# Performance work log

Measured on AMD Instinct MI355X. Metric: run time of the kernel, lower is better.

## Reference

```python
"""One inference step of a 1-layer hybrid streaming encoder (parallel gated Conformer-conv + forgetting-attention mixers, SwiGLU FFN).

Inputs:
  x_prompt   (BATCH, SEQ, D_MODEL)          first SEQ frames of BATCH new streams (positions 0..SEQ-1)
  x_sample   (DEC_BATCH, DEC_SEQ, D_MODEL)  next DEC_SEQ frames of DEC_BATCH running streams (positions PAST_LEN..)
  cache_k    (DEPTH, DEC_BATCH, PAST_LEN, N_HEADS, HEAD_DIM)  forgetting-attention keys of past frames
  cache_v    (DEPTH, DEC_BATCH, PAST_LEN, N_HEADS, HEAD_DIM)  forgetting-attention values of past frames
  cache_logf (DEPTH, DEC_BATCH, PAST_LEN, N_HEADS)            per-row, per-head log forget value log f[j]
  state_conv (DEPTH, DEC_BATCH, CONV_WIDTH-1, D_CONV)         last 30 GLU outputs (depthwise-conv input rows)
  followed by the weights (per-layer weights carry a leading DEPTH axis).

Returns the tuple
  (y_prompt    (BATCH, SEQ, D_MODEL),
   y_sample    (DEC_BATCH, DEC_SEQ, D_MODEL),
   k_prompt    (DEPTH, BATCH, SEQ, N_HEADS, HEAD_DIM),
   v_prompt    (DEPTH, BATCH, SEQ, N_HEADS, HEAD_DIM),
   logf_prompt (DEPTH, BATCH, SEQ, N_HEADS),
   conv_prompt (DEPTH, BATCH, CONV_WIDTH-1, D_CONV),
   k_sample    (DEPTH, DEC_BATCH, DEC_SEQ, N_HEADS, HEAD_DIM),
   v_sample    (DEPTH, DEC_BATCH, DEC_SEQ, N_HEADS, HEAD_DIM),
   logf_sample (DEPTH, DEC_BATCH, DEC_SEQ, N_HEADS),
   conv_sample (DEPTH, DEC_BATCH, CONV_WIDTH-1, D_CONV))
"""
import jax, jax.numpy as jnp
from jax import lax

D_MODEL = 1024
BATCH = 4
SEQ = 4096
DEPTH = 1
DEC_BATCH = 16
DEC_SEQ = 32
PAST_LEN = 4096

N_HEADS = 8
HEAD_DIM = 64
D_ATTN = N_HEADS * HEAD_DIM
D_CONV = D_MODEL // 2
CONV_WIDTH = 31
D_FF = ((8 * D_MODEL // 3 + 255) // 256) * 256
Q_BLOCK = 128
RMS_EPS = 1e-6
LN_EPS = 1e-5
NEG = -1e30
D_IN = 2 * D_CONV + 3 * D_ATTN + N_HEADS + 2 * D_MODEL


def rmsnorm(x, g):
    xf = x.astype(jnp.float32)
    y = xf * lax.rsqrt(jnp.mean(xf * xf, axis=-1, keepdims=True) + RMS_EPS)
    return (y * g.astype(jnp.float32)).astype(x.dtype)


def layernorm(x, g, b):
    xf = x.astype(jnp.float32)
    mu = jnp.mean(xf, axis=-1, keepdims=True)
    var = jnp.mean(jnp.square(xf - mu), axis=-1, keepdims=True)
    y = (xf - mu) * lax.rsqrt(var + LN_EPS)
    return (y * g.astype(jnp.float32) + b.astype(jnp.float32)).astype(x.dtype)


def depthwise_causal(xpad, w_dw, b_dw):
    out = lax.conv_general_dilated(
        xpad, w_dw[:, None, :].astype(xpad.dtype), window_strides=(1,), padding='VALID',
        dimension_numbers=('NWC', 'WIO', 'NWC'), feature_group_count=D_CONV)
    return out + b_dw.astype(out.dtype)


def fox_block(q, k, v, cq, ck, q_pos, k_pos):
    s = jnp.einsum('bqhd,bkhd->bhqk', q.astype(jnp.float32), k.astype(jnp.float32)) * (HEAD_DIM ** -0.5)
    decay = jnp.transpose(cq, (0, 2, 1))[:, :, :, None] - jnp.transpose(ck, (0, 2, 1))[:, :, None, :]
    mask = k_pos[None, :] <= q_pos[:, None]
    s = jnp.where(mask[None, None], s + decay, NEG)
    p = jax.nn.softmax(s, axis=-1)
    return jnp.einsum('bhqk,bkhd->bqhd', p, v.astype(jnp.float32)).astype(v.dtype)


def fox_prompt(q, k, v, logf):
    B, S = q.shape[0], q.shape[1]
    c = jnp.cumsum(logf, axis=1)
    pos = jnp.arange(S)
    nb = S // Q_BLOCK
    qb = jnp.transpose(q.reshape(B, nb, Q_BLOCK, N_HEADS, HEAD_DIM), (1, 0, 2, 3, 4))
    cb = jnp.transpose(c.reshape(B, nb, Q_BLOCK, N_HEADS), (1, 0, 2, 3))
    pb = pos.reshape(nb, Q_BLOCK)
    out = lax.map(lambda a: fox_block(a[0], k, v, a[1], c, a[2], pos), (qb, cb, pb))
    return jnp.transpose(out, (1, 0, 2, 3, 4)).reshape(B, S, N_HEADS, HEAD_DIM)


def fox_sample(q, k, v, logf, cache_k, cache_v, cache_logf):
    P, T = cache_k.shape[1], q.shape[1]
    kk = jnp.concatenate([cache_k.astype(k.dtype), k], axis=1)
    vv = jnp.concatenate([cache_v.astype(v.dtype), v], axis=1)
    c = jnp.cumsum(jnp.concatenate([cache_logf.astype(jnp.float32), logf], axis=1), axis=1)
    k_pos = jnp.arange(P + T)
    q_pos = P + jnp.arange(T)
    return fox_block(q, kk, vv, c[:, P:], c, q_pos, k_pos)


def layer(x, conv_hist, attend, norm_mix_g, w_in, b_f, w_dw, b_dw, ln_g, ln_b,
          w_conv_pw, w_attn_o, w_out, norm_ffn_g, w_gate, w_up, w_down):
    B, T, _ = x.shape
    u = rmsnorm(x, norm_mix_g) @ w_in
    o = 2 * D_CONV
    glu_in = u[..., :o]
    q = u[..., o:o + D_ATTN].reshape(B, T, N_HEADS, HEAD_DIM); o += D_ATTN
    k = u[..., o:o + D_ATTN].reshape(B, T, N_HEADS, HEAD_DIM); o += D_ATTN
    v = u[..., o:o + D_ATTN].reshape(B, T, N_HEADS, HEAD_DIM); o += D_ATTN
    f_logit = u[..., o:o + N_HEADS]; o += N_HEADS
    g_conv = u[..., o:o + D_MODEL]; o += D_MODEL
    g_attn = u[..., o:o + D_MODEL]
    logf = jax.nn.log_sigmoid(f_logit.astype(jnp.float32) + b_f.astype(jnp.float32))

    a, gl = jnp.split(glu_in, 2, axis=-1)
    cu = a * jax.nn.sigmoid(gl)
    cpad = jnp.concatenate([conv_hist.astype(cu.dtype), cu], axis=1)
    new_hist = cpad[:, -(CONV_WIDTH - 1):]
    cy = jax.nn.silu(layernorm(depthwise_causal(cpad, w_dw, b_dw), ln_g, ln_b)) @ w_conv_pw

    ao = attend(q, k, v, logf).reshape(B, T, D_ATTN) @ w_attn_o

    mixed = jax.nn.sigmoid(g_conv) * cy + jax.nn.sigmoid(g_attn) * ao
    h = x + mixed @ w_out

    z = rmsnorm(h, norm_ffn_g)
    h = h + (jax.nn.silu(z @ w_gate) * (z @ w_up)) @ w_down
    return h, k, v, logf.astype(x.dtype), new_hist


def setup_inputs(seed: int = 0) -> dict:
    key = jax.random.key(seed)
    ks = jax.random.split(key, 24)
    L = DEPTH

    def nrm(k, shape, scale):
        return jax.random.normal(k, shape, jnp.float32) * scale

    return {
        "x_prompt": nrm(ks[0], (BATCH, SEQ, D_MODEL), 1.0),
        "x_sample": nrm(ks[1], (DEC_BATCH, DEC_SEQ, D_MODEL), 1.0),
        "cache_k": nrm(ks[2], (L, DEC_BATCH, PAST_LEN, N_HEADS, HEAD_DIM), 1.0),
        "cache_v": nrm(ks[3], (L, DEC_BATCH, PAST_LEN, N_HEADS, HEAD_DIM), 1.0),
        "cache_logf": jax.nn.log_sigmoid(nrm(ks[4], (L, DEC_BATCH, PAST_LEN, N_HEADS), 1.0) + 3.0),
        "state_conv": nrm(ks[5], (L, DEC_BATCH, CONV_WIDTH - 1, D_CONV), 1.0),
        "norm_mix_g": 1.0 + nrm(ks[6], (L, D_MODEL), 0.02),
        "w_in": nrm(ks[7], (L, D_MODEL, D_IN), D_MODEL ** -0.5),
        "b_f": jax.random.uniform(ks[8], (L, N_HEADS), jnp.float32, 1.0, 5.0),
        "w_dw": nrm(ks[9], (L, CONV_WIDTH, D_CONV), CONV_WIDTH ** -0.5),
        "b_dw": nrm(ks[10], (L, D_CONV), 0.02),
        "ln_g": 1.0 + nrm(ks[11], (L, D_CONV), 0.02),
        "ln_b": nrm(ks[12], (L, D_CONV), 0.02),
        "w_conv_pw": nrm(ks[13], (L, D_CONV, D_MODEL), D_CONV ** -0.5),
        "w_attn_o": nrm(ks[14], (L, D_ATTN, D_MODEL), D_ATTN ** -0.5),
        "w_out": nrm(ks[15], (L, D_MODEL, D_MODEL), D_MODEL ** -0.5),
        "norm_ffn_g": 1.0 + nrm(ks[16], (L, D_MODEL), 0.02),
        "w_gate": nrm(ks[17], (L, D_MODEL, D_FF), D_MODEL ** -0.5),
        "w_up": nrm(ks[18], (L, D_MODEL, D_FF), D_MODEL ** -0.5),
        "w_down": nrm(ks[19], (L, D_FF, D_MODEL), D_FF ** -0.5),
        "final_norm_g": 1.0 + nrm(ks[20], (D_MODEL,), 0.02),
    }


def reference(x_prompt, x_sample, cache_k, cache_v, cache_logf, state_conv,
              norm_mix_g, w_in, b_f, w_dw, b_dw, ln_g, ln_b, w_conv_pw, w_attn_o, w_out,
              norm_ffn_g, w_gate, w_up, w_down, final_norm_g):
    hp, hs = x_prompt, x_sample
    kp_l, vp_l, fp_l, cp_l = [], [], [], []
    ks_l, vs_l, fs_l, cs_l = [], [], [], []
    for l in range(DEPTH):
        wts = (norm_mix_g[l], w_in[l], b_f[l], w_dw[l], b_dw[l], ln_g[l], ln_b[l],
               w_conv_pw[l], w_attn_o[l], w_out[l], norm_ffn_g[l], w_gate[l], w_up[l], w_down[l])
        zero_hist = jnp.zeros((hp.shape[0], CONV_WIDTH - 1, D_CONV), hp.dtype)
        hp, kp, vp, fp, cp = layer(hp, zero_hist, fox_prompt, *wts)
        ck, cv, cf = cache_k[l], cache_v[l], cache_logf[l]
        attend_s = lambda q, k, v, lf: fox_sample(q, k, v, lf, ck, cv, cf)
        hs, ksn, vsn, fsn, csn = layer(hs, state_conv[l], attend_s, *wts)
        kp_l.append(kp); vp_l.append(vp); fp_l.append(fp); cp_l.append(cp)
        ks_l.append(ksn); vs_l.append(vsn); fs_l.append(fsn); cs_l.append(csn)
    y_prompt = rmsnorm(hp, final_norm_g)
    y_sample = rmsnorm(hs, final_norm_g)
    return (y_prompt, y_sample,
            jnp.stack(kp_l), jnp.stack(vp_l), jnp.stack(fp_l), jnp.stack(cp_l),
            jnp.stack(ks_l), jnp.stack(vs_l), jnp.stack(fs_l), jnp.stack(cs_l))
```

## Files before the change

kernel.hip:

```cpp
#include <hip/hip_runtime.h>
#include <hip/hip_cooperative_groups.h>
#include <cstdio>
#include <cstdint>
#include <cmath>
namespace cg = cooperative_groups;
constexpr int DM = 1024, MP = 16384, MS = 512, MT = MP + MS, SEQ = 4096, NH = 8, HD = 64, DA = 512, DC = 512, CW = 31, DFF = 2816, DIN = 4616, PAST = 4096, DB = 16, DS = 32;
constexpr int NIN = 4608, NGU = 2 * DFF;
constexpr size_t OFF_Y = 0, OFF_KP = (size_t)MT * DM, OFF_VP = OFF_KP + (size_t)MP * DA, OFF_LFP = OFF_VP + (size_t)MP * DA, OFF_CVP = OFF_LFP + (size_t)MP * NH,
                 OFF_KS = OFF_CVP + (size_t)4 * 30 * DC, OFF_VS = OFF_KS + (size_t)MS * DA, OFF_LFS = OFF_VS + (size_t)MS * DA, OFF_CVS = OFF_LFS + (size_t)MS * NH, OUT_TOTAL = OFF_CVS + (size_t)DB * 30 * DC;
static_assert(OUT_TOTAL == 35045376, "output size");
constexpr float LOG2E = 1.4426950408889634f;
constexpr float QSCALE = 0.125f * LOG2E;
#define N_LAUNCHES 1
namespace pg8 {
#define PG8_LAS __attribute__((address_space(3)))
typedef unsigned short bf16_t;
typedef short bf16x8 __attribute__((ext_vector_type(8)));
typedef float f32x4 __attribute__((ext_vector_type(4)));
typedef unsigned u32x4 __attribute__((ext_vector_type(4)));
constexpr int BM = 256, BK = 64, HALF = 128, HTB = HALF * BK * 2  , STAGE_BYTES = 8 * HTB, NXCD = 8, WGM = 8;

__host__ __device__ __forceinline__ int lds_byte(int r, int c) { const int st = (r >> 4) * 2 + (c >> 5), rr = r & 15, cc = c & 31, ob = rr * 64 + cc * 2; return st * 1024 + (ob ^ (((ob >> 9) & 1) << 5)); }
__host__ __device__ __forceinline__ void stage_rc(int b, int& R, int& C) { const int st = b / 1024, sb = b % 1024, swz = sb ^ (((sb >> 9) & 1) << 5); R = (st >> 1) * 16 + swz / 64; C = (st & 1) * 32 + (swz % 64) / 2; }
__host__ __device__ __forceinline__ int perm32(int rho) { const int n = rho >> 4, i = rho & 15; return 8 * (i >> 2) + 4 * n + (i & 3); }

struct Unit { int pm, pn; };
struct Gemm { const bf16_t* A; const bf16_t* Bt; int M, N, K; };

struct StaticOrder {
    int nM, nN, nwg, G, c;
    __host__ __device__ void init(int M, int N, int G_, int c_) { nM = M / BM; nN = N / BM; nwg = nM * nN; G = G_; c = c_; }
    __host__ __device__ bool next(int i, Unit& u) const {
        const long L = (long)i * G + c; if (L >= nwg) return false;
        int wgid = (int)L; { const int q = nwg / NXCD, r = nwg % NXCD, xcd = wgid % NXCD, off = wgid / NXCD; wgid = (xcd < r ? xcd * (q + 1) : r * (q + 1) + (xcd - r) * q) + off; }
        const int nig = WGM * nN, gid = wgid / nig, fm = gid * WGM, gsz = (nM - fm) < WGM ? (nM - fm) : WGM;
        u.pm = fm + ((wgid % nig) % gsz); u.pn = (wgid % nig) / gsz; return true;
    }
    __device__ __forceinline__ void a_ready(const Unit&) const {}
    __device__ __forceinline__ void done(const Unit&) const {}
};

__device__ __forceinline__ unsigned cvt_pk_bf16(float lo, float hi) { unsigned r; asm volatile("v_cvt_pk_bf16_f32 %0, %1, %2" : "=v"(r) : "v"(lo), "v"(hi)); return r; }
typedef float f32x2 __attribute__((ext_vector_type(2)));
template <class Epi, class Sched, bool ALIGN_EPI = false, bool SP2 = false>
__device__ __forceinline__ void gemm_phase(PG8_LAS unsigned char* lds, const Gemm g, const Sched& S, const Epi& E) {
    const int tid = threadIdx.x, wid = __builtin_amdgcn_readfirstlane(tid >> 6), lane = tid & 63, wr = wid >> 2, wc = wid & 3, fr = lane & 15, fq = lane >> 4;
    const int K = g.K, nt = K / BK;
    unsigned voffA[2], voffB[2];
#pragma unroll
    for (int i = 0; i < 2; ++i) { int R, C; stage_rc(tid * 16 + i * 8192, R, C); const int Rb = Epi::PERM ? ((R & ~31) + perm32(R & 31)) : R;
        voffA[i] = (unsigned)(R * K + C) * 2u; voffB[i] = (unsigned)(Rb * K + C) * 2u; }
    const size_t kstep = (size_t)(BK * 2);
    const size_t hstep = (size_t)HALF * K * 2;
    const size_t tstep = 2 * hstep;
    const unsigned ldsw = (unsigned)wid * 1024u;
    const int aoff = lds_byte(wr * 64 + fr, fq * 8), boff = lds_byte(wc * 32 + fr, fq * 8);
#define PG8_SA(b, h) (((b) * 2 + (h)) * HTB)
#define PG8_SB(b, h) ((4 + (b) * 2 + (h)) * HTB)
#define PG8_STAGE(bufoff, gbase, voff) do { _Pragma("unroll") for (int _i = 0; _i < 2; ++_i) \
        __builtin_amdgcn_global_load_lds((const unsigned*)((const char*)(gbase) + (voff)[_i]), (PG8_LAS unsigned*)(lds + (bufoff) + ldsw + _i * 8192), 16, 0, 0); } while (0)
#define PG8_LDA(dst, b, h) do { _Pragma("unroll") for (int m = 0; m < 4; ++m) _Pragma("unroll") for (int k = 0; k < 2; ++k) dst[m][k] = *(const PG8_LAS bf16x8*)(lds + PG8_SA(b, h) + aoff + m * 2048 + k * 1024); } while (0)
#define PG8_LDB(dst, b, h) do { _Pragma("unroll") for (int n = 0; n < 2; ++n) _Pragma("unroll") for (int k = 0; k < 2; ++k) dst[n][k] = *(const PG8_LAS bf16x8*)(lds + PG8_SB(b, h) + boff + n * 2048 + k * 1024); } while (0)
#define PG8_MMA(ai, bj, At, Bt) do { __builtin_amdgcn_s_setprio(1); _Pragma("unroll") for (int m = 0; m < 4; ++m) _Pragma("unroll") for (int n = 0; n < 2; ++n) _Pragma("unroll") for (int k = 0; k < 2; ++k) \
        acc[ai][bj][m][n] = __builtin_amdgcn_mfma_f32_16x16x32_bf16(Bt[n][k], At[m][k], acc[ai][bj][m][n], 0, 0, 0); __builtin_amdgcn_s_setprio(0); } while (0)
#define PG8_WAIT_V(n) asm volatile("s_waitcnt vmcnt(" #n ")" ::: "memory")
#define PG8_WAIT_L(n) asm volatile("s_waitcnt lgkmcnt(" #n ")" ::: "memory")
#define PG8_BAR __builtin_amdgcn_s_barrier()
#define PG8_SCHED __builtin_amdgcn_sched_barrier(0)
    Unit cur, nxt; int ui = 0;
    if (!S.next(0, cur)) return;
    f32x4 acc[2][2][4][2];
#pragma unroll
    for (int a = 0; a < 2; ++a)
#pragma unroll
        for (int b = 0; b < 2; ++b)
#pragma unroll
            for (int m = 0; m < 4; ++m)
#pragma unroll
                for (int n = 0; n < 2; ++n) acc[a][b][m][n] = (f32x4){0.f, 0.f, 0.f, 0.f};
    bf16x8 At[4][2], B0[2][2], B1[2][2];
    const char* cA = (const char*)g.A + (size_t)cur.pm * tstep; const char* cB = (const char*)g.Bt + (size_t)cur.pn * tstep;
    S.a_ready(cur);
    if constexpr (SP2) {
        PG8_STAGE(PG8_SB(0, 0), cB, voffB); PG8_STAGE(PG8_SB(0, 1), cB + hstep, voffB); PG8_STAGE(PG8_SA(0, 0), cA, voffA); PG8_STAGE(PG8_SA(0, 1), cA + hstep, voffA);
        if (wr == 1) PG8_BAR;
        PG8_WAIT_V(2); PG8_BAR;
        PG8_STAGE(PG8_SB(1, 0), cB + kstep, voffB); PG8_STAGE(PG8_SA(1, 0), cA + kstep, voffA); PG8_STAGE(PG8_SB(1, 1), cB + hstep + kstep, voffB);
        PG8_WAIT_V(6); PG8_BAR;
    } else {
        PG8_STAGE(PG8_SB(0, 0), cB, voffB); PG8_STAGE(PG8_SA(0, 0), cA, voffA); PG8_STAGE(PG8_SB(0, 1), cB + hstep, voffB); PG8_STAGE(PG8_SA(0, 1), cA + hstep, voffA);
        if (wr == 1) PG8_BAR;
        PG8_WAIT_V(4); PG8_BAR;
        PG8_STAGE(PG8_SB(1, 0), cB + kstep, voffB); PG8_STAGE(PG8_SA(1, 0), cA + kstep, voffA); PG8_STAGE(PG8_SB(1, 1), cB + hstep + kstep, voffB);
        PG8_WAIT_V(6); PG8_BAR;
    }
    for (;;) {
        const bool has_next = S.next(ui + 1, nxt);
        const char* nA = has_next ? (const char*)g.A + (size_t)nxt.pm * tstep : cA; const char* nB = has_next ? (const char*)g.Bt + (size_t)nxt.pn * tstep : cB;
        for (int t = 0; t < nt; t += 2) {
            const bool last = (t == nt - 2);
            const char* a1 = cA + (size_t)(t + 1) * kstep;
            const char* a2 = last ? nA : cA + (size_t)(t + 2) * kstep; const char* b2 = last ? nB : cB + (size_t)(t + 2) * kstep;
            const char* a3 = a2 + kstep; const char* b3 = b2 + kstep;
            if (last && has_next) S.a_ready(nxt);
            if constexpr (SP2) {
            PG8_LDB(B0, 0, 0); PG8_LDB(B1, 0, 1); PG8_SCHED; PG8_LDA(At, 0, 0); PG8_STAGE(PG8_SA(1, 1), a1 + hstep, voffA);
            PG8_WAIT_V(8); PG8_WAIT_L(0); PG8_BAR; PG8_MMA(0, 0, At, B0); PG8_MMA(0, 1, At, B1); PG8_BAR; PG8_SCHED;
            PG8_LDA(At, 0, 1); PG8_STAGE(PG8_SB(0, 0), b2, voffB); PG8_STAGE(PG8_SB(0, 1), b2 + hstep, voffB); PG8_STAGE(PG8_SA(0, 0), a2, voffA);
            PG8_WAIT_V(8); PG8_WAIT_L(0); PG8_BAR; PG8_MMA(1, 0, At, B0); PG8_MMA(1, 1, At, B1); PG8_BAR; PG8_SCHED;
            PG8_LDB(B0, 1, 0); PG8_LDB(B1, 1, 1); PG8_SCHED; PG8_LDA(At, 1, 0); PG8_STAGE(PG8_SA(0, 1), a2 + hstep, voffA);
            PG8_WAIT_V(8); PG8_WAIT_L(0); PG8_BAR; PG8_MMA(0, 0, At, B0); PG8_MMA(0, 1, At, B1); PG8_BAR; PG8_SCHED;
            PG8_LDA(At, 1, 1); PG8_STAGE(PG8_SB(1, 0), b3, voffB); PG8_STAGE(PG8_SB(1, 1), b3 + hstep, voffB); PG8_STAGE(PG8_SA(1, 0), a3, voffA);
            PG8_WAIT_V(8); PG8_WAIT_L(0); PG8_BAR; PG8_MMA(1, 0, At, B0); PG8_MMA(1, 1, At, B1); PG8_BAR; PG8_SCHED;
            } else {
            PG8_LDB(B0, 0, 0); PG8_SCHED; PG8_LDA(At, 0, 0); PG8_STAGE(PG8_SA(1, 1), a1 + hstep, voffA);
            PG8_WAIT_L(8); PG8_BAR; PG8_WAIT_L(0); PG8_MMA(0, 0, At, B0); PG8_BAR; PG8_SCHED;
            PG8_LDB(B1, 0, 1); PG8_STAGE(PG8_SB(0, 0), b2, voffB);
            PG8_BAR; PG8_WAIT_L(0); PG8_MMA(0, 1, At, B1); PG8_BAR;
            PG8_LDA(At, 0, 1); PG8_STAGE(PG8_SA(0, 0), a2, voffA);
            PG8_BAR; PG8_WAIT_L(0); PG8_MMA(1, 0, At, B0); PG8_BAR; PG8_SCHED;
            PG8_STAGE(PG8_SB(0, 1), b2 + hstep, voffB);
            PG8_WAIT_V(6); PG8_BAR; PG8_MMA(1, 1, At, B1); PG8_BAR;
            PG8_LDB(B0, 1, 0); PG8_SCHED; PG8_LDA(At, 1, 0); PG8_STAGE(PG8_SA(0, 1), a2 + hstep, voffA);
            PG8_WAIT_L(8); PG8_BAR; PG8_WAIT_L(0); PG8_MMA(0, 0, At, B0); PG8_BAR; PG8_SCHED;
            PG8_LDB(B1, 1, 1); PG8_STAGE(PG8_SB(1, 0), b3, voffB);
            PG8_BAR; PG8_WAIT_L(0); PG8_MMA(0, 1, At, B1); PG8_BAR;
            PG8_LDA(At, 1, 1); PG8_STAGE(PG8_SA(1, 0), a3, voffA);
            PG8_BAR; PG8_WAIT_L(0); PG8_MMA(1, 0, At, B0); PG8_BAR; PG8_SCHED;
            PG8_STAGE(PG8_SB(1, 1), b3 + hstep, voffB);
            PG8_WAIT_V(6); PG8_BAR; PG8_MMA(1, 1, At, B1); PG8_BAR;
            }
        }
        if constexpr (ALIGN_EPI) { if (wr == 0) PG8_BAR; }
        if constexpr (!Epi::AFTER_DRAIN) { E(acc, cur, wr, wc, fr, fq); S.done(cur); }
        if (!has_next) break;
#pragma unroll
        for (int a = 0; a < 2; ++a)
#pragma unroll
            for (int b = 0; b < 2; ++b)
#pragma unroll
                for (int m = 0; m < 4; ++m)
#pragma unroll
                    for (int n = 0; n < 2; ++n) acc[a][b][m][n] = (f32x4){0.f, 0.f, 0.f, 0.f};
        cur = nxt; cA = nA; cB = nB; ++ui;
        if constexpr (ALIGN_EPI) { if (wr == 1) PG8_BAR; }
    }
    PG8_WAIT_V(0);
    if constexpr (!ALIGN_EPI) { if (wr == 0) PG8_BAR; }
    PG8_BAR;
    if constexpr (Epi::AFTER_DRAIN) { E.fused(acc, cur, wr, wc, fr, fq, lds, wid, lane); S.done(cur); }
#undef PG8_SA
#undef PG8_SB
#undef PG8_STAGE
#undef PG8_LDA
#undef PG8_LDB
#undef PG8_MMA
#undef PG8_WAIT_V
#undef PG8_WAIT_L
#undef PG8_BAR
#undef PG8_SCHED
}
__device__ __forceinline__ float bf2f(unsigned short b) { return __uint_as_float((unsigned)b << 16); }
__device__ __forceinline__ float sigm(float x) { return __builtin_amdgcn_rcpf(1.0f + __expf(-x)); }
__device__ __forceinline__ u32x4 pack8(const f32x4 a, const f32x4 b) { u32x4 w; w.x = cvt_pk_bf16(a[0], a[1]); w.y = cvt_pk_bf16(a[2], a[3]); w.z = cvt_pk_bf16(b[0], b[1]); w.w = cvt_pk_bf16(b[2], b[3]); return w; }
__device__ __forceinline__ void unpack8(const u32x4 w, f32x4& a, f32x4& b) {
    a[0] = __uint_as_float(w.x << 16); a[1] = __uint_as_float(w.x & 0xffff0000u); a[2] = __uint_as_float(w.y << 16); a[3] = __uint_as_float(w.y & 0xffff0000u);
    b[0] = __uint_as_float(w.z << 16); b[1] = __uint_as_float(w.z & 0xffff0000u); b[2] = __uint_as_float(w.w << 16); b[3] = __uint_as_float(w.w & 0xffff0000u); }
__device__ __forceinline__ f32x4 sigm4(f32x4 v) { f32x4 r; r[0] = sigm(v[0]); r[1] = sigm(v[1]); r[2] = sigm(v[2]); r[3] = sigm(v[3]); return r; }

struct EpiIn {
    static constexpr bool PERM = true, AFTER_DRAIN = false;
    const float* rstd; bf16_t *CU, *Q, *K, *V, *GC, *GA; float* out;
    __device__ __forceinline__ void operator()(const f32x4 (&acc)[2][2][4][2], const Unit& u, int wr, int wc, int fr, int fq) const {
        const int pn = u.pn, row0 = u.pm * BM + wr * 64 + fr, cl = wc * 32 + 8 * fq;
#pragma unroll
        for (int ai = 0; ai < 2; ++ai)
#pragma unroll
            for (int m = 0; m < 4; ++m) {
                const int row = row0 + ai * HALF + m * 16; const float rs = rstd[row];
                if (pn < 4) {
                    const f32x4 a0 = acc[ai][0][m][0] * rs, a1 = acc[ai][0][m][1] * rs, g0 = acc[ai][1][m][0] * rs, g1 = acc[ai][1][m][1] * rs;
                    const f32x4 c0 = a0 * sigm4(g0), c1 = a1 * sigm4(g1); const int ch = 128 * pn + cl;
                    *(u32x4*)(CU + (size_t)row * DC + ch) = pack8(c0, c1);
                    float* hd = nullptr;
                    if (row < MP) { const int t = row & (SEQ - 1); if (t >= SEQ - 30) hd = out + OFF_CVP + ((size_t)(row >> 12) * 30 + (t - (SEQ - 30))) * DC + ch; }
                    else { const int sr = row - MP, t = sr & 31; if (t >= 2) hd = out + OFF_CVS + ((size_t)(sr >> 5) * 30 + (t - 2)) * DC + ch; }
                    if (hd) { *(f32x4*)hd = c0; *(f32x4*)(hd + 4) = c1; }
                } else if (pn < 10) {
                    const int which = (pn - 4) >> 1;
#pragma unroll
                    for (int bj = 0; bj < 2; ++bj) {
                        const int col = ((pn - 4) & 1) * 256 + bj * HALF + cl; const f32x4 v0 = acc[ai][bj][m][0] * rs, v1 = acc[ai][bj][m][1] * rs;
                        if (which == 0) { *(u32x4*)(Q + (size_t)row * DA + col) = pack8(v0 * QSCALE, v1 * QSCALE); }
                        else { bf16_t* B = which == 1 ? K : V; *(u32x4*)(B + (size_t)row * DA + col) = pack8(v0, v1);
                            float* d = (row < MP) ? out + (which == 1 ? OFF_KP : OFF_VP) + (size_t)row * DA + col : out + (which == 1 ? OFF_KS : OFF_VS) + (size_t)(row - MP) * DA + col;
                            *(f32x4*)d = v0; *(f32x4*)(d + 4) = v1; }
                    }
                } else {
                    bf16_t* B = pn < 14 ? GC : GA;
#pragma unroll
                    for (int bj = 0; bj < 2; ++bj) {
                        const int col = ((pn - 10) & 3) * 256 + bj * HALF + cl; const f32x4 v0 = acc[ai][bj][m][0] * rs, v1 = acc[ai][bj][m][1] * rs;
                        *(u32x4*)(B + (size_t)row * DM + col) = pack8(sigm4(v0), sigm4(v1)); }
                }
            }
    }
};
template <bool ADD> struct EpiMix {
    static constexpr bool PERM = true, AFTER_DRAIN = false;
    const bf16_t* G; bf16_t* MIX;
    __device__ __forceinline__ void operator()(const f32x4 (&acc)[2][2][4][2], const Unit& u, int wr, int wc, int fr, int fq) const {
        const int row0 = u.pm * BM + wr * 64 + fr, col0 = u.pn * BM + wc * 32 + 8 * fq;
#pragma unroll
        for (int ai = 0; ai < 2; ++ai)
#pragma unroll
            for (int m = 0; m < 4; ++m) {
                const size_t ro = (size_t)(row0 + ai * HALF + m * 16) * DM + col0;
#pragma unroll
                for (int bj = 0; bj < 2; ++bj) {
                    f32x4 g0, g1; unpack8(*(const u32x4*)(G + ro + bj * HALF), g0, g1);
                    f32x4 v0 = acc[ai][bj][m][0] * g0, v1 = acc[ai][bj][m][1] * g1;
                    if (ADD) { f32x4 o0, o1; unpack8(*(const u32x4*)(MIX + ro + bj * HALF), o0, o1); v0 += o0; v1 += o1; }
                    *(u32x4*)(MIX + ro + bj * HALF) = pack8(v0, v1); }
            }
    }
};
struct EpiOut {
    static constexpr bool PERM = true, AFTER_DRAIN = false;
    const float *xp, *xs; bf16_t* HB; float* SS;
    __device__ __forceinline__ void operator()(const f32x4 (&acc)[2][2][4][2], const Unit& u, int wr, int wc, int fr, int fq) const {
        const int row0 = u.pm * BM + wr * 64 + fr, col0 = u.pn * BM + wc * 32 + 8 * fq;
#pragma unroll
        for (int ai = 0; ai < 2; ++ai)
#pragma unroll
            for (int m = 0; m < 4; ++m) {
                const int row = row0 + ai * HALF + m * 16; const size_t ro = (size_t)row * DM + col0;
                const float* xr = (row < MP) ? xp + ro : xs + (ro - (size_t)MP * DM);
                float ss = 0.f;
#pragma unroll
                for (int bj = 0; bj < 2; ++bj) {
                    const f32x4 h0 = acc[ai][bj][m][0] + *(const f32x4*)(xr + bj * HALF), h1 = acc[ai][bj][m][1] + *(const f32x4*)(xr + bj * HALF + 4);
                    *(u32x4*)(HB + ro + bj * HALF) = pack8(h0, h1);
                    ss += (h0[0] * h0[0] + h0[1] * h0[1]) + (h0[2] * h0[2] + h0[3] * h0[3]) + (h1[0] * h1[0] + h1[1] * h1[1]) + (h1[2] * h1[2] + h1[3] * h1[3]); }
                ss += __shfl_xor(ss, 16); ss += __shfl_xor(ss, 32);
                if (fq == 0) SS[(size_t)row * 16 + u.pn * 4 + wc] = ss;
            }
    }
};
struct EpiGU {
    static constexpr bool PERM = true, AFTER_DRAIN = false;
    const float* SS; bf16_t* ACT;
    __device__ __forceinline__ void operator()(const f32x4 (&acc)[2][2][4][2], const Unit& u, int wr, int wc, int fr, int fq) const {
        const int row0 = u.pm * BM + wr * 64 + fr, ch = u.pn * HALF + wc * 32 + 8 * fq;
#pragma unroll
        for (int ai = 0; ai < 2; ++ai)
#pragma unroll
            for (int m = 0; m < 4; ++m) {
                const int row = row0 + ai * HALF + m * 16; const f32x4* sp = (const f32x4*)(SS + (size_t)row * 16);
                const f32x4 s0 = sp[0], s1 = sp[1], s2 = sp[2], s3 = sp[3];
                const float tot = ((s0[0] + s0[1]) + (s0[2] + s0[3])) + ((s1[0] + s1[1]) + (s1[2] + s1[3])) + ((s2[0] + s2[1]) + (s2[2] + s2[3])) + ((s3[0] + s3[1]) + (s3[2] + s3[3]));
                const float rs = 1.0f / sqrtf(tot * (1.0f / DM) + 1e-6f);
                const f32x4 g0 = acc[ai][0][m][0] * rs, g1 = acc[ai][0][m][1] * rs, u0 = acc[ai][1][m][0] * rs, u1 = acc[ai][1][m][1] * rs;
                *(u32x4*)(ACT + (size_t)row * DFF + ch) = pack8(g0 * sigm4(g0) * u0, g1 * sigm4(g1) * u1);
            }
    }
};
struct EpiDown {
    static constexpr bool PERM = true, AFTER_DRAIN = false;
    const bf16_t* HB; float* Y; float* SS;
    __device__ __forceinline__ void operator()(const f32x4 (&acc)[2][2][4][2], const Unit& u, int wr, int wc, int fr, int fq) const {
        const int row0 = u.pm * BM + wr * 64 + fr, col0 = u.pn * BM + wc * 32 + 8 * fq;
#pragma unroll
        for (int ai = 0; ai < 2; ++ai)
#pragma unroll
            for (int m = 0; m < 4; ++m) {
                const int row = row0 + ai * HALF + m * 16; const size_t ro = (size_t)row * DM + col0;
                float ss = 0.f;
#pragma unroll
                for (int bj = 0; bj < 2; ++bj) {
                    f32x4 r0, r1; unpack8(*(const u32x4*)(HB + ro + bj * HALF), r0, r1);
                    const f32x4 h0 = acc[ai][bj][m][0] + r0, h1 = acc[ai][bj][m][1] + r1;
                    *(f32x4*)(Y + ro + bj * HALF) = h0; *(f32x4*)(Y + ro + bj * HALF + 4) = h1;
                    ss += (h0[0] * h0[0] + h0[1] * h0[1]) + (h0[2] * h0[2] + h0[3] * h0[3]) + (h1[0] * h1[0] + h1[1] * h1[1]) + (h1[2] * h1[2] + h1[3] * h1[3]); }
                ss += __shfl_xor(ss, 16); ss += __shfl_xor(ss, 32);
                if (fq == 0) SS[(size_t)row * 16 + u.pn * 4 + wc] = ss;
            }
    }
};
}
#define LAS __attribute__((address_space(3)))
typedef unsigned short bf16;
typedef LAS unsigned char* ldsp;
typedef __attribute__((ext_vector_type(8))) short bf16x8;
typedef __attribute__((ext_vector_type(4))) short s16x4;
typedef __attribute__((ext_vector_type(16))) float f32x16;
typedef __attribute__((ext_vector_type(4))) float f32x4;
typedef __attribute__((ext_vector_type(4))) unsigned u32x4;
typedef __attribute__((ext_vector_type(2))) unsigned u32x2;
constexpr int NWAVES = 8, NTHREADS = 512;
constexpr int LDS_BYTES = 147456;
constexpr int LDS_QW = 147200;
constexpr int LDS_XB = 147216;
constexpr size_t CTL_BAR_BYTE = 16384, CTL_ZERO_BYTES = 65536;

__device__ __forceinline__ float wave_sum(float v) {
#pragma unroll
    for (int o = 1; o < 64; o <<= 1) v += __shfl_xor(v, o);
    return v;
}
__device__ __forceinline__ float bf2f(unsigned short b) { return __uint_as_float((unsigned)b << 16); }
__device__ __forceinline__ unsigned cvtpk(float lo, float hi) { return pg8::cvt_pk_bf16(lo, hi); }
#define BLOCK_BAR() asm volatile("s_waitcnt vmcnt(0) lgkmcnt(0)\n\ts_barrier" ::: "memory")
#define XB_TMO      128
#define XB_XCNT(j)  (256  + 64 * (j))
#define XB_XSUB(j)  (1280 + 64 * (j))
#define XB_XGEN(j)  (2304 + 64 * (j))
#define XB_TOP      3328
#define XB_TOPGEN   3392
#define XCD_BAR_WORDS 3456
#define XB_SPIN_CAP (1u << 18)

__device__ __forceinline__ unsigned xb_ld(unsigned* p)              { return __hip_atomic_load(p, __ATOMIC_RELAXED, __HIP_MEMORY_SCOPE_AGENT); }
__device__ __forceinline__ unsigned xb_add(unsigned* p, unsigned v) { return __hip_atomic_fetch_add(p, v, __ATOMIC_RELAXED, __HIP_MEMORY_SCOPE_AGENT); }
__device__ __forceinline__ unsigned xb_xcc_id() { return (unsigned)__builtin_amdgcn_s_getreg((3 << 11) | 20) & 0xFu; }
#define XB_SPIN(cond, bar) do { unsigned _sp = 0; while (cond) { __builtin_amdgcn_s_sleep(1); \
    if ((++_sp & 255u) == 0u) { if (xb_ld(&(bar)[XB_TMO])) break; if (_sp > XB_SPIN_CAP) { atomicAdd(&(bar)[XB_TMO], 1u); break; } } } } while (0)

struct XcdBarrier {
    unsigned* bar; unsigned x;
    volatile LAS unsigned* st;
};

__device__ __forceinline__ XcdBarrier xcd_barrier_post(unsigned* bar, volatile LAS unsigned* st) {
    XcdBarrier b; b.bar = bar; b.x = xb_xcc_id(); b.st = st;
    if (threadIdx.x == 0) (void)xb_add(&bar[XB_XCNT(b.x)], 1u);
    return b;
}
__device__ __forceinline__ void xcd_barrier_complete(unsigned* bar, unsigned x, unsigned& nloc, unsigned& nx) {
    const unsigned G = gridDim.x * gridDim.y * gridDim.z;
    unsigned sum, cnt, mine, sp = 0u;
    for (;;) {
        sum = 0u; cnt = 0u; mine = 0u;
#pragma unroll
        for (unsigned j = 0; j < 16; ++j) { const unsigned c = xb_ld(&bar[XB_XCNT(j)]); sum += c; cnt += (c > 0u) ? 1u : 0u; mine = (j == x) ? c : mine; }
        if (sum == G) break;
        __builtin_amdgcn_s_sleep(1);
        if ((++sp & 255u) == 0u) { if (xb_ld(&bar[XB_TMO])) break; if (sp > XB_SPIN_CAP) { atomicAdd(&bar[XB_TMO], 1u); break; } }
    }
    nloc = mine > 0u ? mine : 1u; nx = cnt > 0u ? cnt : 1u;
}

__device__ __forceinline__ void xcd_barrier(const XcdBarrier& b) {
    asm volatile("s_waitcnt vmcnt(0)" ::: "memory");
    __syncthreads();
    if (threadIdx.x == 0) {
        unsigned* bar = b.bar;
        __builtin_amdgcn_s_waitcnt(0);
        unsigned nloc = b.st[0], nx = b.st[1];
        if (nloc == 0u) { xcd_barrier_complete(bar, b.x, nloc, nx); b.st[0] = nloc; b.st[1] = nx; }
        const unsigned old = xb_add(&bar[XB_XSUB(b.x)], 1u);
        const unsigned gen = old / nloc;
        if (old + 1u == (gen + 1u) * nloc) {
            __builtin_amdgcn_fence(__ATOMIC_RELEASE, "agent");
            asm volatile("s_waitcnt vmcnt(0)" ::: "memory");
            const unsigned og = xb_add(&bar[XB_TOP], 1u);
            const unsigned tg = og / nx;
            if (og + 1u == (tg + 1u) * nx) xb_add(&bar[XB_TOPGEN], 1u);
            else XB_SPIN(xb_ld(&bar[XB_TOPGEN]) == tg, bar);
            __builtin_amdgcn_fence(__ATOMIC_ACQUIRE, "agent");
            xb_add(&bar[XB_XGEN(b.x)], 1u);
            asm volatile("s_waitcnt vmcnt(0)" ::: "memory");
        } else {
            XB_SPIN(xb_ld(&bar[XB_XGEN(b.x)]) == gen, bar);
            __builtin_amdgcn_fence(__ATOMIC_ACQUIRE, "agent");
            asm volatile("s_waitcnt vmcnt(0)" ::: "memory");
        }
    }
    __syncthreads();
}


constexpr size_t MiB = 1u << 20;
constexpr size_t WS_CTL = 0, WS_WIN = 1 * MiB, WS_WPW = 10 * MiB, WS_WAO = 11 * MiB, WS_WOUT = 12 * MiB, WS_WGU = 14 * MiB, WS_WDN = 25 * MiB, WS_RSTD = 31 * MiB,
                 WS_SS = 32 * MiB, WS_SS2 = 34 * MiB, WS_CBP = 36 * MiB, WS_CBS = 37 * MiB, WS_XB = 40 * MiB, WS_CU = 73 * MiB, WS_Q = 90 * MiB, WS_K = 107 * MiB, WS_V = 124 * MiB,
                 WS_GC = 141 * MiB, WS_GA = 174 * MiB, WS_CS = 207 * MiB, WS_AO = 224 * MiB, WS_MIX = 241 * MiB, WS_H = 274 * MiB, WS_HB = 340 * MiB, WS_ACT = 373 * MiB, WS_END = 464 * MiB;
constexpr int CBS_PITCH = 4160;

struct Args { const float* in[21]; float* out; unsigned char* ws; int ph_lo, ph_hi, qmask, pad; };

__device__ __forceinline__ void transpose_item(const float* W, int N, int K, int src_col0, int k0, bf16* WT, int dst_row0, const float* gk, LAS float* scr, int lane) {
    float tmp[32];
    const float* wp = W + (size_t)(k0 + (lane >> 5)) * N + src_col0 + (lane & 31);
#pragma unroll
    for (int i = 0; i < 32; ++i) tmp[i] = wp[(size_t)(2 * i) * N];
    const int c = lane & 7;
    f32x4 g0 = {1.f, 1.f, 1.f, 1.f}, g1 = g0;
    if (gk) { g0 = *(const f32x4*)(gk + k0 + 8 * c); g1 = *(const f32x4*)(gk + k0 + 8 * c + 4); }
#pragma unroll
    for (int i = 0; i < 32; ++i) scr[(2 * i + (lane >> 5)) * 33 + (lane & 31)] = tmp[i];
    asm volatile("s_waitcnt lgkmcnt(0)" ::: "memory");
#pragma unroll
    for (int j = 0; j < 4; ++j) { const int n = (lane >> 3) + 8 * j; const LAS float* s = scr + (8 * c) * 33 + n;
        u32x4 o; o.x = cvtpk(s[0 * 33] * g0[0], s[1 * 33] * g0[1]); o.y = cvtpk(s[2 * 33] * g0[2], s[3 * 33] * g0[3]); o.z = cvtpk(s[4 * 33] * g1[0], s[5 * 33] * g1[1]); o.w = cvtpk(s[6 * 33] * g1[2], s[7 * 33] * g1[3]);
        *(u32x4*)(WT + (size_t)(dst_row0 + n) * K + k0 + 8 * c) = o; }
    asm volatile("s_waitcnt lgkmcnt(0)" ::: "memory");
}

__device__ __forceinline__ void p0_prologue(const Args& a, ldsp lds, int wave, int lane) {
    unsigned char* ws = a.ws;
    const int gw = blockIdx.x * NWAVES + wave, NGW = gridDim.x * NWAVES;
    if (blockIdx.x == 0 && threadIdx.x == 0) __hip_atomic_store((unsigned*)(ws + WS_CTL), 0u, __ATOMIC_RELAXED, __HIP_MEMORY_SCOPE_AGENT);
    LAS float* gwf = (LAS float*)lds;
    { const float* win = a.in[7]; const float* g = a.in[6];
      for (int e = threadIdx.x; e < 8 * DM; e += NTHREADS) { const int k = e >> 3, h = e & 7; gwf[h * DM + k] = win[(size_t)k * DIN + 2560 + h] * g[k]; } }
    LAS float* scr = (LAS float*)(lds + 32768 + wave * 8448);
    constexpr int I_IN = (DM / 64) * (NIN / 32), I_PW = (DC / 64) * (DM / 32), I_AO = (DA / 64) * (DM / 32), I_OUT = (DM / 64) * (DM / 32), I_GU = (DM / 64) * (NGU / 32), I_DN = (DFF / 64) * (DM / 32);
    constexpr int NITEMS = I_IN + I_PW + I_AO + I_OUT + I_GU + I_DN;
    for (int it = gw; it < NITEMS; it += NGW) {
        int r = it;
        if (r < I_IN) { const int nblk = NIN / 32, kb = r / nblk, nb = r % nblk, n = 32 * nb; int src;
            if (n < 1024) { const int pn = n >> 8, rr = n & 255; src = rr < 128 ? 128 * pn + rr : 512 + 128 * pn + (rr - 128); } else if (n < 2560) src = n; else src = n + 8;
            transpose_item(a.in[7], DIN, DM, src, 64 * kb, (bf16*)(ws + WS_WIN), n, a.in[6], scr, lane); continue; } r -= I_IN;
        if (r < I_PW) { const int nblk = DM / 32, kb = r / nblk, nb = r % nblk; transpose_item(a.in[13], DM, DC, 32 * nb, 64 * kb, (bf16*)(ws + WS_WPW), 32 * nb, nullptr, scr, lane); continue; } r -= I_PW;
        if (r < I_AO) { const int nblk = DM / 32, kb = r / nblk, nb = r % nblk; transpose_item(a.in[14], DM, DA, 32 * nb, 64 * kb, (bf16*)(ws + WS_WAO), 32 * nb, nullptr, scr, lane); continue; } r -= I_AO;
        if (r < I_OUT) { const int nblk = DM / 32, kb = r / nblk, nb = r % nblk; transpose_item(a.in[15], DM, DM, 32 * nb, 64 * kb, (bf16*)(ws + WS_WOUT), 32 * nb, nullptr, scr, lane); continue; } r -= I_OUT;
        if (r < I_GU) { const int nblk = NGU / 32, kb = r / nblk, nb = r % nblk, n = 32 * nb, pn = n >> 8, rr = n & 255;
            const float* src = rr < 128 ? a.in[17] : a.in[18]; const int sc = rr < 128 ? 128 * pn + rr : 128 * pn + (rr - 128);
            transpose_item(src, DFF, DM, sc, 64 * kb, (bf16*)(ws + WS_WGU), n, a.in[16], scr, lane); continue; } r -= I_GU;
        { const int nblk = DM / 32, kb = r / nblk, nb = r % nblk; transpose_item(a.in[19], DM, DFF, 32 * nb, 64 * kb, (bf16*)(ws + WS_WDN), 32 * nb, nullptr, scr, lane); }
    }
    __syncthreads();
    float* rstd = (float*)(ws + WS_RSTD); bf16* XB = (bf16*)(ws + WS_XB); const float* bfv = a.in[8];
    for (int m = gw; m < MT; m += NGW) {
        const float* xrow = (m < MP) ? a.in[0] + (size_t)m * DM : a.in[1] + (size_t)(m - MP) * DM;
        const f32x4* xr = (const f32x4*)xrow + lane;
        f32x4 v[4]; float s = 0.f;
#pragma unroll
        for (int j = 0; j < 4; ++j) { v[j] = xr[64 * j]; s += (v[j].x * v[j].x + v[j].y * v[j].y) + (v[j].z * v[j].z + v[j].w * v[j].w); }
        const float rs = 1.0f / sqrtf(wave_sum(s) * (1.0f / DM) + 1e-6f);
        unsigned long long* o8 = (unsigned long long*)(XB + (size_t)m * DM) + lane;
#pragma unroll
        for (int j = 0; j < 4; ++j) o8[64 * j] = (unsigned long long)cvtpk(v[j].x, v[j].y) | ((unsigned long long)cvtpk(v[j].z, v[j].w) << 32);
        float f[8];
#pragma unroll
        for (int h = 0; h < 8; ++h) { float acc = 0.f;
#pragma unroll
            for (int j = 0; j < 4; ++j) { const f32x4 w = *(const LAS f32x4*)(gwf + h * DM + 4 * lane + 256 * j); acc += (v[j].x * w.x + v[j].y * w.y) + (v[j].z * w.z + v[j].w * w.w); }
            f[h] = wave_sum(acc); }
        float fl = f[0];
#pragma unroll
        for (int h = 1; h < 8; ++h) fl = (lane == h) ? f[h] : fl;
        if (lane == 0) rstd[m] = rs;
        if (lane < 8) { const float z = fl * rs + bfv[lane]; const float lf = fminf(z, 0.f) - log1pf(expf(-fabsf(z)));
            float* dst = (m < MP) ? a.out + OFF_LFP + (size_t)m * NH + lane : a.out + OFF_LFS + (size_t)(m - MP) * NH + lane; *dst = lf; }
    }
}

__device__ __forceinline__ void cumsum_phase(const Args& a, int wave, int lane) {
    const int gw = ((int)blockIdx.x - ((int)gridDim.x - 20)) * NWAVES + wave;
    if (gw < 0 || gw >= 160) return;
    unsigned char* ws = a.ws;
    const float* src; float* dst; const float* extra = nullptr;
    if (gw < 32) { const int b = gw >> 3, h = gw & 7; src = a.out + OFF_LFP + (size_t)b * SEQ * NH + h; dst = (float*)(ws + WS_CBP) + (size_t)gw * SEQ; }
    else { const int s = gw - 32, b = s >> 3, h = s & 7; src = a.in[4] + (size_t)b * PAST * NH + h; dst = (float*)(ws + WS_CBS) + (size_t)s * CBS_PITCH; extra = a.out + OFF_LFS + (size_t)b * DS * NH + h; }
    const float* p = src + (size_t)lane * 64 * NH;
    float v[64];
#pragma unroll
    for (int i = 0; i < 64; ++i) v[i] = p[i * NH];
    float tot = 0.f;
#pragma unroll
    for (int i = 0; i < 64; ++i) tot += v[i];
    float incl = tot;
#pragma unroll
    for (int o = 1; o < 64; o <<= 1) { const float t = __shfl_up(incl, o); if (lane >= o) incl += t; }
    float run = incl - tot;
#pragma unroll
    for (int i = 0; i < 64; ++i) { run += v[i]; dst[lane * 64 + i] = -run * LOG2E; }
    if (extra) {
        const float total = __shfl(incl, 63);
        float x = (lane < 32) ? extra[lane * NH] : 0.f; float ic = x;
#pragma unroll
        for (int o = 1; o < 64; o <<= 1) { const float t = __shfl_up(ic, o); if (lane >= o) ic += t; }
        dst[PAST + lane] = (lane < 32) ? -(total + ic) * LOG2E : 0.f;
    }
}

namespace att {
__device__ __forceinline__ int crow(int r, int hi) { return (r & 3) + 8 * (r >> 2) + 4 * hi; }
#define SBAR() __builtin_amdgcn_sched_barrier(0)
__device__ __forceinline__ void qkt(f32x16& p0, f32x16& p1, const LAS unsigned char* Kslot, const bf16x8* qr, int r32, int hi) {
    const LAS unsigned char* kb = Kslot + hi * 1024 + r32 * 16;
    f32x16 z = {};
#pragma unroll
    for (int d0 = 0; d0 < 4; ++d0) {
        const bf16x8 b0 = *(const LAS bf16x8*)(kb + d0 * 2048), b1 = *(const LAS bf16x8*)(kb + d0 * 2048 + 512);
        if (d0 == 0) { p0 = __builtin_amdgcn_mfma_f32_32x32x16_bf16(b0, qr[0], z, 0, 0, 0); p1 = __builtin_amdgcn_mfma_f32_32x32x16_bf16(b1, qr[0], z, 0, 0, 0); }
        else { p0 = __builtin_amdgcn_mfma_f32_32x32x16_bf16(b0, qr[d0], p0, 0, 0, 0); p1 = __builtin_amdgcn_mfma_f32_32x32x16_bf16(b1, qr[d0], p1, 0, 0, 0); } }
}
__device__ __forceinline__ void pv(f32x16* o, int vb, bf16x8 pa0, bf16x8 pa1, bf16x8 pa2, bf16x8 pa3) {
#pragma unroll
    for (int d0 = 0; d0 < 2; ++d0) { s16x4 lo[4], hi[4];
#pragma unroll
        for (int ks = 0; ks < 4; ++ks) {
            asm volatile("ds_read_b64_tr_b16 %0,%1 offset:%c2" : "=&v"(lo[ks]) : "v"(vb), "i"(d0 * 4096 + ks * 1024) : "memory");
            asm volatile("ds_read_b64_tr_b16 %0,%1 offset:%c2" : "=&v"(hi[ks]) : "v"(vb), "i"(d0 * 4096 + ks * 1024 + 512) : "memory"); }
        asm volatile("s_waitcnt lgkmcnt(0)" ::: "memory"); SBAR();
#define PK(k) (bf16x8){lo[k][0], lo[k][1], lo[k][2], lo[k][3], hi[k][0], hi[k][1], hi[k][2], hi[k][3]}
        o[d0] = __builtin_amdgcn_mfma_f32_32x32x16_bf16(pa0, PK(0), o[d0], 0, 0, 0);
        o[d0] = __builtin_amdgcn_mfma_f32_32x32x16_bf16(pa1, PK(1), o[d0], 0, 0, 0);
        o[d0] = __builtin_amdgcn_mfma_f32_32x32x16_bf16(pa2, PK(2), o[d0], 0, 0, 0);
        o[d0] = __builtin_amdgcn_mfma_f32_32x32x16_bf16(pa3, PK(3), o[d0], 0, 0, 0);
#undef PK
    }
}
__device__ __forceinline__ float rowmax(const f32x16& p0, const f32x16& p1) {
    float m = fmaxf(p0[0], p1[0]);
#pragma unroll
    for (int r = 1; r < 16; ++r) m = fmaxf(m, fmaxf(p0[r], p1[r]));
    auto rr = __builtin_amdgcn_permlane32_swap(__float_as_uint(m), __float_as_uint(m), false, false);
    return fmaxf(__uint_as_float(rr[0]), __uint_as_float(rr[1]));
}
__device__ __forceinline__ void tile_a(const LAS unsigned char* Kslot, const LAS float* bs, const bf16x8* qr, bool mask, int koff, int qrel, int r32, int hi,
                                          float& m_run, float& l_run, f32x16* o, LAS float* wsf, u32x4& pw0, u32x4& pw1, u32x4& pw2, u32x4& pw3) {
    f32x16 p0, p1; qkt(p0, p1, Kslot, qr, r32, hi);
#pragma unroll
    for (int i = 0; i < 4; ++i) { const f32x4 b0 = *(const LAS f32x4*)(bs + 8 * i + 4 * hi), b1 = *(const LAS f32x4*)(bs + 32 + 8 * i + 4 * hi);
#pragma unroll
        for (int j = 0; j < 4; ++j) { p0[4 * i + j] += b0[j]; p1[4 * i + j] += b1[j]; } }
    if (mask) {
#pragma unroll
        for (int r = 0; r < 16; ++r) { const int kv = koff + crow(r, hi); if (kv > qrel) p0[r] = -INFINITY; if (kv + 32 > qrel) p1[r] = -INFINITY; } }
    const float rm = rowmax(p0, p1);
    const float mn = fmaxf(m_run, rm), f = __builtin_amdgcn_exp2f(m_run - mn); m_run = mn;
    float s = 0.f;
#pragma unroll
    for (int r = 0; r < 16; ++r) { p0[r] = __builtin_amdgcn_exp2f(p0[r] - mn); p1[r] = __builtin_amdgcn_exp2f(p1[r] - mn); s += p0[r] + p1[r]; }
    l_run = l_run * f + s;
    if (hi == 0) wsf[r32] = f;
    asm volatile("s_waitcnt lgkmcnt(0)" ::: "memory");
#pragma unroll
    for (int i = 0; i < 4; ++i) { const f32x4 fv = *(const LAS f32x4*)(wsf + 8 * i + 4 * hi);
#pragma unroll
        for (int j = 0; j < 4; ++j) { o[0][4 * i + j] *= fv[j]; o[1][4 * i + j] *= fv[j]; } }
#pragma unroll
    for (int j = 0; j < 4; ++j) { pw0[j] = cvtpk(p0[2 * j], p0[2 * j + 1]); pw1[j] = cvtpk(p0[8 + 2 * j], p0[9 + 2 * j]); pw2[j] = cvtpk(p1[2 * j], p1[2 * j + 1]); pw3[j] = cvtpk(p1[8 + 2 * j], p1[9 + 2 * j]); }
}
__device__ __forceinline__ void tile_core(const LAS unsigned char* Kslot, int vb, const LAS float* bs, const bf16x8* qr, bool mask, int koff, int qrel, int r32, int hi,
                                          float& m_run, float& l_run, f32x16* o, LAS float* wsf) {
    u32x4 pw0, pw1, pw2, pw3;
    tile_a(Kslot, bs, qr, mask, koff, qrel, r32, hi, m_run, l_run, o, wsf, pw0, pw1, pw2, pw3);
    pv(o, vb, __builtin_bit_cast(bf16x8, pw0), __builtin_bit_cast(bf16x8, pw1), __builtin_bit_cast(bf16x8, pw2), __builtin_bit_cast(bf16x8, pw3));
}
__device__ __forceinline__ int vbase(int lane, int hi) { return ((lane >> 4) & 1) * 32 + (lane & 3) * 8 + (4 * hi + ((lane & 15) >> 2)) * 64; }

__device__ __forceinline__ void qkt_b(f32x16& p0, f32x16& p1, const LAS unsigned char* Kslot, const LAS float* bs, const bf16x8* qr, int r32, int hi) {
    const LAS unsigned char* kb = Kslot + hi * 1024 + r32 * 16;
    f32x16 c0, c1;
#pragma unroll
    for (int i = 0; i < 4; ++i) { const f32x4 b0 = *(const LAS f32x4*)(bs + 8 * i + 4 * hi), b1 = *(const LAS f32x4*)(bs + 32 + 8 * i + 4 * hi);
#pragma unroll
        for (int j = 0; j < 4; ++j) { c0[4 * i + j] = b0[j]; c1[4 * i + j] = b1[j]; } }
#pragma unroll
    for (int d0 = 0; d0 < 4; ++d0) {
        const bf16x8 b0 = *(const LAS bf16x8*)(kb + d0 * 2048), b1 = *(const LAS bf16x8*)(kb + d0 * 2048 + 512);
        if (d0 == 0) { p0 = __builtin_amdgcn_mfma_f32_32x32x16_bf16(b0, qr[0], c0, 0, 0, 0); p1 = __builtin_amdgcn_mfma_f32_32x32x16_bf16(b1, qr[0], c1, 0, 0, 0); }
        else { p0 = __builtin_amdgcn_mfma_f32_32x32x16_bf16(b0, qr[d0], p0, 0, 0, 0); p1 = __builtin_amdgcn_mfma_f32_32x32x16_bf16(b1, qr[d0], p1, 0, 0, 0); } }
}
__device__ __forceinline__ float max16x2(const f32x16& p0, const f32x16& p1) {
    float m0 = fmaxf(fmaxf(p0[0], p0[1]), p1[0]), m1 = fmaxf(fmaxf(p0[2], p0[3]), p1[1]);
    m0 = fmaxf(fmaxf(m0, p1[2]), p1[3]);
#pragma unroll
    for (int r = 4; r < 16; r += 4) { m0 = fmaxf(fmaxf(m0, p0[r]), p0[r + 1]); m1 = fmaxf(fmaxf(m1, p0[r + 2]), p0[r + 3]); m0 = fmaxf(fmaxf(m0, p1[r]), p1[r + 1]); m1 = fmaxf(fmaxf(m1, p1[r + 2]), p1[r + 3]); }
    return fmaxf(m0, m1);
}
__device__ __forceinline__ void step2(const LAS unsigned char* K0, int vb, const LAS float* bs, const bf16x8* qr, int r32, int hi, float& m_run, float& l_run, f32x16* o, LAS float* wsf) {
    f32x16 a0, a1, b0, b1;
    qkt_b(a0, a1, K0, bs, qr, r32, hi); qkt_b(b0, b1, K0 + 8192, bs + 64, qr, r32, hi);
    float m = fmaxf(max16x2(a0, a1), max16x2(b0, b1));
    { auto rr = __builtin_amdgcn_permlane32_swap(__float_as_uint(m), __float_as_uint(m), false, false); m = fmaxf(__uint_as_float(rr[0]), __uint_as_float(rr[1])); }
    const float mn = fmaxf(m_run, m), f = __builtin_amdgcn_exp2f(m_run - mn); m_run = mn;
    float s0 = 0.f, s1 = 0.f;
#pragma unroll
    for (int r = 0; r < 16; ++r) { a0[r] = __builtin_amdgcn_exp2f(a0[r] - mn); a1[r] = __builtin_amdgcn_exp2f(a1[r] - mn); s0 += a0[r]; s1 += a1[r]; }
#pragma unroll
    for (int r = 0; r < 16; ++r) { b0[r] = __builtin_amdgcn_exp2f(b0[r] - mn); b1[r] = __builtin_amdgcn_exp2f(b1[r] - mn); s0 += b0[r]; s1 += b1[r]; }
    l_run = l_run * f + (s0 + s1);
    if (__any(f != 1.0f)) {
        if (hi == 0) wsf[r32] = f;
        asm volatile("s_waitcnt lgkmcnt(0)" ::: "memory");
#pragma unroll
        for (int i = 0; i < 4; ++i) { const f32x4 fv = *(const LAS f32x4*)(wsf + 8 * i + 4 * hi);
#pragma unroll
            for (int j = 0; j < 4; ++j) { o[0][4 * i + j] *= fv[j]; o[1][4 * i + j] *= fv[j]; } }
    }
    u32x4 pw0, pw1, pw2, pw3;
#pragma unroll
    for (int j = 0; j < 4; ++j) { pw0[j] = cvtpk(a0[2 * j], a0[2 * j + 1]); pw1[j] = cvtpk(a0[8 + 2 * j], a0[9 + 2 * j]); pw2[j] = cvtpk(a1[2 * j], a1[2 * j + 1]); pw3[j] = cvtpk(a1[8 + 2 * j], a1[9 + 2 * j]); }
    pv(o, vb, __builtin_bit_cast(bf16x8, pw0), __builtin_bit_cast(bf16x8, pw1), __builtin_bit_cast(bf16x8, pw2), __builtin_bit_cast(bf16x8, pw3));
#pragma unroll
    for (int j = 0; j < 4; ++j) { pw0[j] = cvtpk(b0[2 * j], b0[2 * j + 1]); pw1[j] = cvtpk(b0[8 + 2 * j], b0[9 + 2 * j]); pw2[j] = cvtpk(b1[2 * j], b1[2 * j + 1]); pw3[j] = cvtpk(b1[8 + 2 * j], b1[9 + 2 * j]); }
    pv(o, vb + 8192, __builtin_bit_cast(bf16x8, pw0), __builtin_bit_cast(bf16x8, pw1), __builtin_bit_cast(bf16x8, pw2), __builtin_bit_cast(bf16x8, pw3));
}

constexpr int PL_K = 0, PL_V = 32768, PL_B = 65536, PL_WS = 66560, PL_OST = 69632;
__device__ __forceinline__ void prompt_unit(int b, int h, int qb, const bf16* Q, const bf16* K, const bf16* V, const float* CB, bf16* O, ldsp lds) {
    int tid_ = threadIdx.x; asm volatile("" : "+v"(tid_));
    const int tid = tid_, lane = tid & 63, r32 = lane & 31, hi = lane >> 5; const int wid = __builtin_amdgcn_readfirstlane(tid >> 6);
    const size_t rowbase = (size_t)b * SEQ; const int q0 = qb * 256;
    const bf16* Qw = Q + (rowbase + q0 + wid * 32) * DA + h * HD;
    const bf16* Kh = K + rowbase * DA + h * HD; const bf16* Vh = V + rowbase * DA + h * HD;
    const float* cb = CB + (size_t)(b * NH + h) * SEQ;
    const bf16* ksrc = Kh + (size_t)lane * DA + wid * 8;
    const bf16* vsrc = Vh + (size_t)(16 * (wid & 3) + (lane >> 2)) * DA + (wid >> 2) * 32 + (lane & 3) * 8;
    const int NT2 = (q0 + 256) / 128;
#define DMA_STEP(t, slot) do { _Pragma("unroll") for (int sub_ = 0; sub_ < 2; ++sub_) { \
        __builtin_amdgcn_global_load_lds((const unsigned*)(ksrc + (size_t)(2 * (t) + sub_) * 64 * DA), (LAS unsigned*)(lds + PL_K + (slot) * 16384 + sub_ * 8192 + wid * 1024), 16, 0, 0); \
        __builtin_amdgcn_global_load_lds((const unsigned*)(vsrc + (size_t)(2 * (t) + sub_) * 64 * DA), (LAS unsigned*)(lds + PL_V + (slot) * 16384 + sub_ * 8192 + wid * 1024), 16, 0, 0); } \
        if (wid < 2) __builtin_amdgcn_global_load_lds((const unsigned*)(cb + (2 * (t) + wid) * 64 + lane), (LAS unsigned*)(lds + PL_B + (slot) * 512 + wid * 256), 4, 0, 0); } while (0)
    DMA_STEP(0, 0);
    bf16x8 qr[4];
#pragma unroll
    for (int d0 = 0; d0 < 4; ++d0) qr[d0] = *(const bf16x8*)(Qw + (size_t)r32 * DA + d0 * 16 + hi * 8);
    float m_run = -1e30f, l_run = 0.f; f32x16 o[2]; o[0] = f32x16{}; o[1] = f32x16{};
    LAS float* wsf = (LAS float*)(lds + PL_WS + wid * 256);
    const int lds0 = (int)(unsigned)(uintptr_t)lds;
    const int vb0 = lds0 + PL_V + vbase(lane, hi);
    const int qrel = wid * 32 + r32;
    for (int t = 0; t < NT2; ++t) {
        BLOCK_BAR();
        const int slot = t & 1;
        if (t + 1 < NT2) DMA_STEP(t + 1, slot ^ 1);
        const int jb2 = t - (NT2 - 2);
        if (jb2 < 0) step2(lds + PL_K + slot * 16384, vb0 + slot * 16384, (const LAS float*)(lds + PL_B + slot * 512), qr, r32, hi, m_run, l_run, o, wsf);
        else {
#pragma unroll
            for (int sub = 0; sub < 2; ++sub) { const int js = 2 * jb2 + sub;
                if (64 * js <= wid * 32 + 31)
                    tile_core(lds + PL_K + slot * 16384 + sub * 8192, vb0 + slot * 16384 + sub * 8192, (const LAS float*)(lds + PL_B + slot * 512 + sub * 256), qr, true, 64 * js, qrel, r32, hi, m_run, l_run, o, wsf); }
        }
    }
#undef DMA_STEP
    { auto rr = __builtin_amdgcn_permlane32_swap(__float_as_uint(l_run), __float_as_uint(l_run), false, false); l_run = __uint_as_float(rr[0]) + __uint_as_float(rr[1]); }
    if (hi == 0) wsf[32 + r32] = l_run;
    asm volatile("s_waitcnt lgkmcnt(0)" ::: "memory");
    float rli[16];
#pragma unroll
    for (int r = 0; r < 16; ++r) rli[r] = 1.0f / wsf[32 + crow(r, hi)];
    bf16* Ow = O + (rowbase + q0 + wid * 32) * DA + h * HD;
    { LAS bf16* stg = (LAS bf16*)(lds + PL_OST + wid * 4096);
#pragma unroll
      for (int r = 0; r < 16; ++r) { const int orow = crow(r, hi);
#pragma unroll
          for (int d0 = 0; d0 < 2; ++d0) { const float v = o[d0][r] * rli[r]; stg[orow * 64 + d0 * 32 + r32] = (bf16)(cvtpk(v, v) & 0xffffu); } }
      asm volatile("s_waitcnt lgkmcnt(0)" ::: "memory");
#pragma unroll
      for (int i = 0; i < 4; ++i) { const int row = i * 8 + (lane >> 3), ch = lane & 7; const u32x4 v = *(const LAS u32x4*)(stg + row * 64 + ch * 8); *(u32x4*)(Ow + (size_t)row * DA + ch * 8) = v; } }
    BLOCK_BAR();
}

constexpr int SL_B = 131072, SL_WS = 133120, SL_M = 135168, SL_L = 136192;
__device__ __forceinline__ void sample_unit(int b, int h, const Args& a, ldsp lds) {
    int tid_ = threadIdx.x; asm volatile("" : "+v"(tid_));
    const int tid = tid_, lane = tid & 63, r32 = lane & 31, hi = lane >> 5; const int wid = __builtin_amdgcn_readfirstlane(tid >> 6);
    unsigned char* ws = a.ws;
    const bf16* Q = (const bf16*)(ws + WS_Q); const bf16* Kn = (const bf16*)(ws + WS_K); const bf16* Vn = (const bf16*)(ws + WS_V); bf16* O = (bf16*)(ws + WS_AO);
    const float* cbs = (const float*)(ws + WS_CBS) + (size_t)(b * NH + h) * CBS_PITCH;
    const size_t srow = (size_t)MP + (size_t)b * DS;
    const float* ck = a.in[2] + ((size_t)b * PAST * NH + h) * HD; const float* cv = a.in[3] + ((size_t)b * PAST * NH + h) * HD;
    ldsp Kw = lds + wid * 16384; ldsp Vw = Kw + 8192;
    LAS float* bsw = (LAS float*)(lds + SL_B + wid * 256); LAS float* wsf = (LAS float*)(lds + SL_WS + wid * 256);
    bf16x8 qr[4];
#pragma unroll
    for (int d0 = 0; d0 < 4; ++d0) qr[d0] = *(const bf16x8*)(Q + (srow + r32) * DA + h * HD + d0 * 16 + hi * 8);
    float m_run = -1e30f, l_run = 0.f; f32x16 o[2]; o[0] = f32x16{}; o[1] = f32x16{};
    const int vb0 = (int)(unsigned)(uintptr_t)Vw + vbase(lane, hi);
    const int f4 = lane & 15, kq = lane >> 4; const int voff = (kq * DA + 4 * f4) * 4;
    const __amdgpu_buffer_rsrc_t rk = __builtin_amdgcn_make_buffer_rsrc((void*)ck, 0, PAST * 2048, 0x00027000), rv = __builtin_amdgcn_make_buffer_rsrc((void*)cv, 0, PAST * 2048, 0x00027000);
    const int koffK = (f4 >> 1) * 1024 + (f4 & 1) * 8;
    const int koffV = (f4 >> 3) * 4096 + ((f4 & 7) >> 1) * 16 + (f4 & 1) * 8;
    f32x4 kreg[8];
#pragma unroll
    for (int i = 0; i < 8; ++i) kreg[i] = __builtin_bit_cast(f32x4, __builtin_amdgcn_raw_buffer_load_b128(rk, voff, (512 * wid + 4 * i) * 2048, 0));
    for (int tt = 0; tt < 8; ++tt) {
        const int key0 = 512 * wid + 64 * tt;
        { f32x4 kreg2[8];
#pragma unroll
          for (int i = 0; i < 8; ++i) kreg2[i] = __builtin_bit_cast(f32x4, __builtin_amdgcn_raw_buffer_load_b128(rk, voff, (key0 + 32 + 4 * i) * 2048, 0));
#pragma unroll
          for (int i = 0; i < 8; ++i) { const int key = 4 * i + kq; u32x2 w; w.x = cvtpk(kreg[i].x, kreg[i].y); w.y = cvtpk(kreg[i].z, kreg[i].w); *(LAS u32x2*)(Kw + koffK + key * 16) = w; }
#pragma unroll
          for (int i = 0; i < 8; ++i) { const int key = 32 + 4 * i + kq; u32x2 w; w.x = cvtpk(kreg2[i].x, kreg2[i].y); w.y = cvtpk(kreg2[i].z, kreg2[i].w); *(LAS u32x2*)(Kw + koffK + key * 16) = w; } }
        asm volatile("" ::: "memory");
        f32x4 vreg[16];
#pragma unroll
        for (int i = 0; i < 16; ++i) vreg[i] = __builtin_bit_cast(f32x4, __builtin_amdgcn_raw_buffer_load_b128(rv, voff, (key0 + 4 * i) * 2048, 0));
        bsw[lane] = cbs[key0 + lane];
        asm volatile("s_waitcnt lgkmcnt(0)" ::: "memory");
        u32x4 pw0, pw1, pw2, pw3;
        tile_a(Kw, bsw, qr, false, 0, 0, r32, hi, m_run, l_run, o, wsf, pw0, pw1, pw2, pw3);
        asm volatile("" ::: "memory");
#pragma unroll
        for (int i = 0; i < 16; ++i) { const int key = 4 * i + kq; u32x2 w; w.x = cvtpk(vreg[i].x, vreg[i].y); w.y = cvtpk(vreg[i].z, vreg[i].w); *(LAS u32x2*)(Vw + koffV + (key >> 4) * 1024 + (key & 15) * 64) = w; }
        asm volatile("" ::: "memory");
        if (tt < 7) {
#pragma unroll
            for (int i = 0; i < 8; ++i) kreg[i] = __builtin_bit_cast(f32x4, __builtin_amdgcn_raw_buffer_load_b128(rk, voff, (key0 + 64 + 4 * i) * 2048, 0)); }
        asm volatile("s_waitcnt lgkmcnt(0)" ::: "memory");
        pv(o, vb0, __builtin_bit_cast(bf16x8, pw0), __builtin_bit_cast(bf16x8, pw1), __builtin_bit_cast(bf16x8, pw2), __builtin_bit_cast(bf16x8, pw3));
    }
    if (wid == 7) {
        const int key = lane >> 1, half = lane & 1;
        const u32x4* kp = (const u32x4*)(Kn + (srow + key) * DA + h * HD + half * 32); const u32x4* vp = (const u32x4*)(Vn + (srow + key) * DA + h * HD + half * 32);
#pragma unroll
        for (int c = 0; c < 4; ++c) { *(LAS u32x4*)(Kw + (4 * half + c) * 1024 + key * 16) = kp[c]; *(LAS u32x4*)(Kw + (4 * half + c) * 1024 + (key + 32) * 16) = (u32x4){0u, 0u, 0u, 0u}; }
#pragma unroll
        for (int c = 0; c < 4; ++c) { *(LAS u32x4*)(Vw + (half * 4 + (key >> 4)) * 1024 + ((key & 15) * 4 + c) * 16) = vp[c]; *(LAS u32x4*)(Vw + (half * 4 + 2 + (key >> 4)) * 1024 + ((key & 15) * 4 + c) * 16) = (u32x4){0u, 0u, 0u, 0u}; }
        bsw[lane] = cbs[PAST + lane];
        asm volatile("s_waitcnt lgkmcnt(0)" ::: "memory");
        tile_core(Kw, vb0, bsw, qr, true, 0, r32, r32, hi, m_run, l_run, o, wsf);
    }
    { auto rr = __builtin_amdgcn_permlane32_swap(__float_as_uint(l_run), __float_as_uint(l_run), false, false); l_run = __uint_as_float(rr[0]) + __uint_as_float(rr[1]); }
    LAS float* Mw = (LAS float*)(lds + SL_M); LAS float* Lw = (LAS float*)(lds + SL_L);
    if (hi == 0) { Mw[wid * 32 + r32] = m_run; Lw[wid * 32 + r32] = l_run; }
    BLOCK_BAR();
    float M = -1e30f;
#pragma unroll
    for (int w = 0; w < 8; ++w) M = fmaxf(M, Mw[w * 32 + r32]);
    float L = 0.f;
#pragma unroll
    for (int w = 0; w < 8; ++w) L += Lw[w * 32 + r32] * __builtin_amdgcn_exp2f(Mw[w * 32 + r32] - M);
    const float g = __builtin_amdgcn_exp2f(m_run - M) / L;
    if (hi == 0) wsf[r32] = g;
    asm volatile("s_waitcnt lgkmcnt(0)" ::: "memory");
    LAS float* OW = (LAS float*)Kw;
#pragma unroll
    for (int r = 0; r < 16; ++r) { const int q = crow(r, hi); const float gg = wsf[q];
#pragma unroll
        for (int d0 = 0; d0 < 2; ++d0) OW[q * 64 + d0 * 32 + r32] = o[d0][r] * gg; }
    BLOCK_BAR();
    { const int q = tid >> 4, d = (tid & 15) * 4; f32x4 acc = {0.f, 0.f, 0.f, 0.f};
#pragma unroll
      for (int w = 0; w < 8; ++w) acc += *(const LAS f32x4*)(lds + w * 16384 + (q * 64 + d) * 4);
      u32x2 wv; wv.x = cvtpk(acc.x, acc.y); wv.y = cvtpk(acc.z, acc.w); *(u32x2*)(O + (srow + q) * DA + h * HD + d) = wv; }
    BLOCK_BAR();
}
#undef SBAR
}

__device__ __forceinline__ void conv_unit(int u, const Args& a, ldsp lds) {
    int tid_ = threadIdx.x; asm volatile("" : "+v"(tid_));
    const int tid = tid_, lane = tid & 63; const int wid = __builtin_amdgcn_readfirstlane(tid >> 6);
    unsigned char* ws = a.ws; const bf16* CU = (const bf16*)(ws + WS_CU); bf16* CS = (bf16*)(ws + WS_CS);
    const float* wdw = a.in[9]; const float* bdw = a.in[10]; const float* lng = a.in[11]; const float* lnb = a.in[12];
    asm volatile("" : "+s"(wdw), "+s"(bdw), "+s"(lng), "+s"(lnb));
    const int row0 = 32 * u, rw = row0 + 4 * wid, cA = 4 * lane, cB = 256 + 4 * lane;
    LAS f32x4* W4 = (LAS f32x4*)lds;
    for (int e = tid; e < (CW + 6) * (DC / 4); e += NTHREADS) { const int j = (e >> 7) - 3; f32x4 v = {0.f, 0.f, 0.f, 0.f}; if (j >= 0 && j < CW) v = ((const f32x4*)wdw)[e - 3 * (DC / 4)]; W4[e] = v; }
    constexpr int XOFF = (CW + 6) * DC * 4;
    LAS u32x4* X4 = (LAS u32x4*)(lds + XOFF);
    if (row0 < MP) { const int t0 = (row0 & (SEQ - 1)) - 30;
        for (int e = tid; e < 62 * 64; e += NTHREADS) { const int r = e >> 6; u32x4 v = {0u, 0u, 0u, 0u};
            if (t0 + r >= 0) v = *(const u32x4*)(CU + (size_t)(row0 - 30 + r) * DC + (e & 63) * 8);
            X4[e] = v; } }
    else { const int b = (row0 - MP) >> 5; const float* st = a.in[5] + (size_t)b * 30 * DC;
        for (int e = tid; e < 62 * 64; e += NTHREADS) { const int r = e >> 6; u32x4 v;
            if (r >= 30) v = *(const u32x4*)(CU + (size_t)(row0 - 30 + r) * DC + (e & 63) * 8);
            else { const float* p = st + (size_t)r * DC + (e & 63) * 8; v = pg8::pack8(*(const f32x4*)p, *(const f32x4*)(p + 4)); }
            X4[e] = v; } }
    const f32x4 biasA = *(const f32x4*)(bdw + cA), biasB = *(const f32x4*)(bdw + cB);
    f32x4 accA[4], accB[4], wA[4], wB[4];
#pragma unroll
    for (int r = 0; r < 4; ++r) { accA[r] = biasA; accB[r] = biasB; wA[r] = (f32x4){0.f, 0.f, 0.f, 0.f}; wB[r] = wA[r]; }
    BLOCK_BAR();
    const LAS unsigned char* xrow = lds + XOFF + (4 * wid) * 1024;
#pragma unroll 4
    for (int i = 0; i < 34; ++i) {
        wA[0] = W4[(i + 3) * (DC / 4) + lane]; wB[0] = W4[(i + 3) * (DC / 4) + 64 + lane];
        const u32x2 xa = *(const LAS u32x2*)(xrow + i * 1024 + cA * 2), xb = *(const LAS u32x2*)(xrow + i * 1024 + cB * 2);
        f32x4 fa, fb;
        fa[0] = __uint_as_float(xa.x << 16); fa[1] = __uint_as_float(xa.x & 0xffff0000u); fa[2] = __uint_as_float(xa.y << 16); fa[3] = __uint_as_float(xa.y & 0xffff0000u);
        fb[0] = __uint_as_float(xb.x << 16); fb[1] = __uint_as_float(xb.x & 0xffff0000u); fb[2] = __uint_as_float(xb.y << 16); fb[3] = __uint_as_float(xb.y & 0xffff0000u);
#pragma unroll
        for (int r = 0; r < 4; ++r) { accA[r] += wA[r] * fa; accB[r] += wB[r] * fb; }
        wA[3] = wA[2]; wA[2] = wA[1]; wA[1] = wA[0]; wB[3] = wB[2]; wB[2] = wB[1]; wB[1] = wB[0];
    }
    const f32x4 gA = *(const f32x4*)(lng + cA), gB = *(const f32x4*)(lng + cB), bA = *(const f32x4*)(lnb + cA), bB = *(const f32x4*)(lnb + cB);
#pragma unroll
    for (int r = 0; r < 4; ++r) {
        f32x4 v0 = accA[r], v1 = accB[r];
        const float mean = wave_sum((v0.x + v0.y) + (v0.z + v0.w) + (v1.x + v1.y) + (v1.z + v1.w)) * (1.0f / DC);
        v0 = v0 - mean; v1 = v1 - mean;
        const float var = wave_sum((v0.x * v0.x + v0.y * v0.y) + (v0.z * v0.z + v0.w * v0.w) + (v1.x * v1.x + v1.y * v1.y) + (v1.z * v1.z + v1.w * v1.w)) * (1.0f / DC);
        const float rs = 1.0f / sqrtf(var + 1e-5f);
        f32x4 y0 = v0 * rs * gA + bA, y1 = v1 * rs * gB + bB;
        y0 = y0 * pg8::sigm4(y0); y1 = y1 * pg8::sigm4(y1);
        bf16* o = CS + (size_t)(rw + r) * DC;
        *(u32x2*)(o + cA) = (u32x2){cvtpk(y0[0], y0[1]), cvtpk(y0[2], y0[3])}; *(u32x2*)(o + cB) = (u32x2){cvtpk(y1[0], y1[1]), cvtpk(y1[2], y1[3])}; }
    BLOCK_BAR();
}

constexpr int NU_SAMPLE = DB * NH, NU_PROMPT = 4 * NH * 16, NU_CONV = MT / 32, NU_TOTAL = NU_SAMPLE + NU_PROMPT + NU_CONV;
__device__ __forceinline__ void queue_phase(const Args& a, ldsp lds) {
    unsigned char* ws = a.ws; unsigned* ctr = (unsigned*)(ws + WS_CTL);
    volatile LAS unsigned* qw = (volatile LAS unsigned*)(lds + LDS_QW);
    for (;;) {
        if (threadIdx.x == 0) qw[0] = __hip_atomic_fetch_add(ctr, 1u, __ATOMIC_RELAXED, __HIP_MEMORY_SCOPE_AGENT);
        __syncthreads();
        const int id = (int)qw[0];
        __syncthreads();
        if (id >= NU_TOTAL) break;
        if (id < NU_SAMPLE) { if (a.qmask & 1) att::sample_unit(id >> 3, id & 7, a, lds); }
        else if (id < NU_SAMPLE + NU_PROMPT) { if (a.qmask & 2) { const int j = id - NU_SAMPLE, qb = 15 - (j >> 5), bh = j & 31;
            att::prompt_unit(bh >> 3, bh & 7, qb, (const bf16*)(ws + WS_Q), (const bf16*)(ws + WS_K), (const bf16*)(ws + WS_V), (const float*)(ws + WS_CBP), (bf16*)(ws + WS_AO), lds); } }
        else if (a.qmask & 4) conv_unit(id - NU_SAMPLE - NU_PROMPT, a, lds);
    }
}

constexpr int SG_PITCH = 68;
template <int K> __device__ __forceinline__ void sg_accum(const bf16* A, const bf16* Bt, int row0, int col0, int wave, int lane, f32x4 (&acc)[2][4]) {
    const int fr = lane & 15, fq = lane >> 4;
    const bf16* ap = A + (size_t)(row0 + fr) * K + 8 * fq; const bf16* bp = Bt + (size_t)(col0 + fr) * K + 8 * fq;
#pragma unroll 2
    for (int ks = wave; ks < K / 32; ks += 8) {
        bf16x8 av[2], bv[4];
#pragma unroll
        for (int mi = 0; mi < 2; ++mi) av[mi] = *(const bf16x8*)(ap + (size_t)mi * 16 * K + ks * 32);
#pragma unroll
        for (int ni = 0; ni < 4; ++ni) bv[ni] = *(const bf16x8*)(bp + (size_t)ni * 16 * K + ks * 32);
#pragma unroll
        for (int mi = 0; mi < 2; ++mi)
#pragma unroll
            for (int ni = 0; ni < 4; ++ni) acc[mi][ni] = __builtin_amdgcn_mfma_f32_16x16x32_bf16(bv[ni], av[mi], acc[mi][ni], 0, 0, 0);
    }
}
__device__ __forceinline__ f32x4 sg_reduce(ldsp lds, const f32x4 (&acc)[2][4], int wave, int lane, int tid) {
    const int fr = lane & 15, fq = lane >> 4;
    LAS float* R = (LAS float*)lds + wave * (32 * SG_PITCH);
#pragma unroll
    for (int mi = 0; mi < 2; ++mi)
#pragma unroll
        for (int ni = 0; ni < 4; ++ni) *(LAS f32x4*)(R + (16 * mi + fr) * SG_PITCH + 16 * ni + 4 * fq) = acc[mi][ni];
    BLOCK_BAR();
    f32x4 sum = {0.f, 0.f, 0.f, 0.f};
#pragma unroll
    for (int w = 0; w < 8; ++w) sum += *(const LAS f32x4*)((LAS float*)lds + w * (32 * SG_PITCH) + (tid >> 4) * SG_PITCH + 4 * (tid & 15));
    BLOCK_BAR();
    return sum;
}
__device__ __forceinline__ f32x4 bf4(const bf16* p) { const u32x2 w = *(const u32x2*)p; f32x4 r; r[0] = __uint_as_float(w.x << 16); r[1] = __uint_as_float(w.x & 0xffff0000u); r[2] = __uint_as_float(w.y << 16); r[3] = __uint_as_float(w.y & 0xffff0000u); return r; }
__device__ __forceinline__ void st_bf4(bf16* p, const f32x4 v) { u32x2 w; w.x = cvtpk(v[0], v[1]); w.y = cvtpk(v[2], v[3]); *(u32x2*)p = w; }
__device__ __forceinline__ float row16_sum(float v) { v += __shfl_xor(v, 1); v += __shfl_xor(v, 2); v += __shfl_xor(v, 4); v += __shfl_xor(v, 8); return v; }
#define SG_ZERO(acc) do { _Pragma("unroll") for (int mi_ = 0; mi_ < 2; ++mi_) _Pragma("unroll") for (int ni_ = 0; ni_ < 4; ++ni_) acc[mi_][ni_] = (f32x4){0.f, 0.f, 0.f, 0.f}; } while (0)
__device__ __forceinline__ void small_mix(const Args& a, ldsp lds, int wave, int lane) {
    unsigned char* ws = a.ws; int tid_ = threadIdx.x; asm volatile("" : "+v"(tid_)); const int tid = tid_;
    for (int u = blockIdx.x; u < 256; u += gridDim.x) {
        const int row0 = MP + 32 * (u >> 4), col0 = 64 * (u & 15);
        f32x4 acc[2][4]; SG_ZERO(acc);
        sg_accum<DC>((const bf16*)(ws + WS_CS), (const bf16*)(ws + WS_WPW), row0, col0, wave, lane, acc);
        const f32x4 r1 = sg_reduce(lds, acc, wave, lane, tid);
        SG_ZERO(acc);
        sg_accum<DA>((const bf16*)(ws + WS_AO), (const bf16*)(ws + WS_WAO), row0, col0, wave, lane, acc);
        const f32x4 r2 = sg_reduce(lds, acc, wave, lane, tid);
        const size_t o = (size_t)(row0 + (tid >> 4)) * DM + col0 + 4 * (tid & 15);
        st_bf4((bf16*)(ws + WS_MIX) + o, bf4((const bf16*)(ws + WS_GC) + o) * r1 + bf4((const bf16*)(ws + WS_GA) + o) * r2);
    }
}
__device__ __forceinline__ void small_out(const Args& a, ldsp lds, int wave, int lane) {
    unsigned char* ws = a.ws; int tid_ = threadIdx.x; asm volatile("" : "+v"(tid_)); const int tid = tid_;
    for (int u = blockIdx.x; u < 256; u += gridDim.x) {
        const int row0 = MP + 32 * (u >> 4), col0 = 64 * (u & 15);
        f32x4 acc[2][4]; SG_ZERO(acc);
        sg_accum<DM>((const bf16*)(ws + WS_MIX), (const bf16*)(ws + WS_WOUT), row0, col0, wave, lane, acc);
        const f32x4 r = sg_reduce(lds, acc, wave, lane, tid);
        const int row = row0 + (tid >> 4); const size_t o = (size_t)row * DM + col0 + 4 * (tid & 15);
        const f32x4 h = r + *(const f32x4*)(a.in[1] + (o - (size_t)MP * DM));
        st_bf4((bf16*)(ws + WS_HB) + o, h);
        const float ss = row16_sum((h[0] * h[0] + h[1] * h[1]) + (h[2] * h[2] + h[3] * h[3]));
        if ((tid & 15) == 0) ((float*)(ws + WS_SS))[(size_t)row * 16 + (u & 15)] = ss;
    }
}
__device__ __forceinline__ void small_down(const Args& a, ldsp lds, int wave, int lane) {
    unsigned char* ws = a.ws; int tid_ = threadIdx.x; asm volatile("" : "+v"(tid_)); const int tid = tid_;
    for (int u = blockIdx.x; u < 256; u += gridDim.x) {
        const int row0 = MP + 32 * (u >> 4), col0 = 64 * (u & 15);
        f32x4 acc[2][4]; SG_ZERO(acc);
        sg_accum<DFF>((const bf16*)(ws + WS_ACT), (const bf16*)(ws + WS_WDN), row0, col0, wave, lane, acc);
        const f32x4 r = sg_reduce(lds, acc, wave, lane, tid);
        const int row = row0 + (tid >> 4); const size_t o = (size_t)row * DM + col0 + 4 * (tid & 15);
        const f32x4 h = r + bf4((const bf16*)(ws + WS_HB) + o);
        *(f32x4*)(a.out + o) = h;
        const float ss = row16_sum((h[0] * h[0] + h[1] * h[1]) + (h[2] * h[2] + h[3] * h[3]));
        if ((tid & 15) == 0) ((float*)(ws + WS_SS2))[(size_t)row * 16 + (u & 15)] = ss;
    }
}

__device__ __forceinline__ void final_norm(const Args& a, int wave, int lane) {
    const int gw = blockIdx.x * NWAVES + wave, NGW = gridDim.x * NWAVES;
    const float* SS2 = (const float*)(a.ws + WS_SS2); const float* g = a.in[20];
    f32x4 gv[4];
#pragma unroll
    for (int j = 0; j < 4; ++j) gv[j] = ((const f32x4*)g)[lane + 64 * j];
    for (int m = gw; m < MT; m += NGW) {
        const float part = (lane < 16) ? SS2[(size_t)m * 16 + lane] : 0.f;
        const float rs = 1.0f / sqrtf(wave_sum(part) * (1.0f / DM) + 1e-6f);
        f32x4* yr = (f32x4*)(a.out + (size_t)m * DM) + lane;
#pragma unroll
        for (int j = 0; j < 4; ++j) { const f32x4 v = yr[64 * j]; yr[64 * j] = v * rs * gv[j]; }
    }
}

constexpr int NPHASE = 8;
__global__ void __launch_bounds__(NTHREADS, 2) fwd_kernel(Args a) {
    extern __shared__ __attribute__((aligned(16))) unsigned char lds_raw[];
    ldsp lds = (ldsp)lds_raw;
    const int tid = threadIdx.x, lane = tid & 63; const int wave = __builtin_amdgcn_readfirstlane(tid >> 6);
    unsigned char* ws = a.ws;
    const int lo = a.ph_lo, hi = a.ph_hi; const int G = gridDim.x, c = blockIdx.x;
#ifdef PHASE_ONLY
#define IN(k) ((k) == PHASE_ONLY && lo <= (k) && (k) < hi)
#else
#define IN(k) (lo <= (k) && (k) < hi)
#endif
    if (tid < 4) ((LAS unsigned*)(lds + LDS_XB))[tid] = 0u;
    __syncthreads();
    XcdBarrier bar; bar.bar = (unsigned*)(ws + WS_CTL + CTL_BAR_BYTE); bar.x = 0; bar.st = nullptr;
    if (hi - lo > 1) bar = xcd_barrier_post((unsigned*)(ws + WS_CTL + CTL_BAR_BYTE), (volatile LAS unsigned*)(lds + LDS_XB));
    if (lo < 0) cg::this_grid().sync();
#define SEAM(k) do { if (IN(k) && IN((k) + 1)) { xcd_barrier(bar); } } while (0)
#ifndef REP0
#define REP0 1
#endif
    if (IN(0)) for (int rep_ = 0; rep_ < REP0; ++rep_) { p0_prologue(a, lds, wave, lane); __syncthreads(); }
    SEAM(0);
#ifndef REP1
#define REP1 1
#endif
    if (IN(1)) for (int rep_ = 0; rep_ < REP1; ++rep_) {
        if (rep_) xcd_barrier(bar);
        cumsum_phase(a, wave, lane);
        pg8::Gemm g{(const bf16*)(ws + WS_XB), (const bf16*)(ws + WS_WIN), MT, NIN, DM}; pg8::StaticOrder S; S.init(MT, NIN, G, c);
        pg8::EpiIn E{(const float*)(ws + WS_RSTD), (bf16*)(ws + WS_CU), (bf16*)(ws + WS_Q), (bf16*)(ws + WS_K), (bf16*)(ws + WS_V), (bf16*)(ws + WS_GC), (bf16*)(ws + WS_GA), a.out};
        pg8::gemm_phase<pg8::EpiIn, pg8::StaticOrder, true, true>(lds, g, S, E);
    }
    SEAM(1);
    if (IN(2)) queue_phase(a, lds);
#ifdef PROBE_Q2
    xcd_barrier(bar); if (blockIdx.x == 0 && threadIdx.x == 0) __hip_atomic_store((unsigned*)(ws + WS_CTL), 0u, __ATOMIC_RELAXED, __HIP_MEMORY_SCOPE_AGENT); xcd_barrier(bar);
    if (IN(2)) queue_phase(a, lds);
#endif
    SEAM(2);
#ifndef REP3
#define REP3 1
#endif
    if (IN(3)) for (int rep_ = 0; rep_ < REP3; ++rep_) {
        if (rep_) xcd_barrier(bar);
        { pg8::Gemm g{(const bf16*)(ws + WS_CS), (const bf16*)(ws + WS_WPW), MP, DM, DC}; pg8::StaticOrder S; S.init(MP, DM, G, c);
          pg8::EpiMix<false> E{(const bf16*)(ws + WS_GC), (bf16*)(ws + WS_MIX)};
          pg8::gemm_phase<pg8::EpiMix<false>, pg8::StaticOrder, true, true>(lds, g, S, E); }
        asm volatile("s_waitcnt vmcnt(0)" ::: "memory"); __syncthreads();
        { pg8::Gemm g{(const bf16*)(ws + WS_AO), (const bf16*)(ws + WS_WAO), MP, DM, DA}; pg8::StaticOrder S; S.init(MP, DM, G, c);
          pg8::EpiMix<true> E{(const bf16*)(ws + WS_GA), (bf16*)(ws + WS_MIX)};
          pg8::gemm_phase<pg8::EpiMix<true>, pg8::StaticOrder, true, true>(lds, g, S, E); }
        small_mix(a, lds, wave, lane);
    }
    SEAM(3);
#ifndef REP4
#define REP4 1
#endif
    if (IN(4)) for (int rep_ = 0; rep_ < REP4; ++rep_) {
        if (rep_) xcd_barrier(bar);
        pg8::Gemm g{(const bf16*)(ws + WS_MIX), (const bf16*)(ws + WS_WOUT), MP, DM, DM}; pg8::StaticOrder S; S.init(MP, DM, G, c);
        pg8::EpiOut E{a.in[0], a.in[1], (bf16*)(ws + WS_HB), (float*)(ws + WS_SS)};
        pg8::gemm_phase<pg8::EpiOut, pg8::StaticOrder, true, true>(lds, g, S, E);
        small_out(a, lds, wave, lane);
    }
    SEAM(4);
#ifndef REP5
#define REP5 1
#endif
    if (IN(5)) for (int rep_ = 0; rep_ < REP5; ++rep_) {
        if (rep_) xcd_barrier(bar);
        pg8::Gemm g{(const bf16*)(ws + WS_HB), (const bf16*)(ws + WS_WGU), MT, NGU, DM}; pg8::StaticOrder S; S.init(MT, NGU, G, c);
        pg8::EpiGU E{(const float*)(ws + WS_SS), (bf16*)(ws + WS_ACT)};
        pg8::gemm_phase<pg8::EpiGU, pg8::StaticOrder, true, true>(lds, g, S, E);
    }
    SEAM(5);
#ifndef REP6
#define REP6 1
#endif
    if (IN(6)) for (int rep_ = 0; rep_ < REP6; ++rep_) {
        if (rep_) xcd_barrier(bar);
        pg8::Gemm g{(const bf16*)(ws + WS_ACT), (const bf16*)(ws + WS_WDN), MP, DM, DFF}; pg8::StaticOrder S; S.init(MP, DM, G, c);
        pg8::EpiDown E{(const bf16*)(ws + WS_HB), a.out, (float*)(ws + WS_SS2)};
        pg8::gemm_phase<pg8::EpiDown, pg8::StaticOrder, true, true>(lds, g, S, E);
        small_down(a, lds, wave, lane);
    }
    SEAM(6);
    if (IN(7)) final_norm(a, wave, lane);
#ifdef PROBE_SYNCS
    for (int i_ = 0; i_ < PROBE_SYNCS; ++i_) xcd_barrier(bar);
#endif
#undef IN
#undef SEAM
}

#ifndef N_LAUNCHES
#define N_LAUNCHES 1
#endif
extern "C" void kernel_launch(void* const* d_in, const int* in_sizes, int n_in, void* d_out, int out_size, void* d_ws, size_t ws_size, hipStream_t stream) {
    static int grid = 0;
    if (grid == 0) {
        if (n_in != 21 || (size_t)out_size != OUT_TOTAL || ws_size < WS_END) { fprintf(stderr, "kernel_launch: unexpected shapes (n_in %d out %d ws %zu)\n", n_in, out_size, ws_size); grid = -1; return; }
        int dev = 0, cus = 0, per_cu = 0;
        hipGetDevice(&dev); hipDeviceGetAttribute(&cus, hipDeviceAttributeMultiprocessorCount, dev);
        hipFuncSetAttribute((const void*)fwd_kernel, hipFuncAttributeMaxDynamicSharedMemorySize, LDS_BYTES);
        hipOccupancyMaxActiveBlocksPerMultiprocessor(&per_cu, (const void*)fwd_kernel, NTHREADS, LDS_BYTES);
        (void)hipGetLastError();
        if (per_cu < 1) fprintf(stderr, "kernel_launch: occupancy query says %d blocks per CU\n", per_cu);
        grid = cus > 0 ? cus : 256;
    }
    if (grid < 0) return;
    if (hipMemsetAsync((char*)d_ws + WS_CTL, 0, CTL_ZERO_BYTES, stream) != hipSuccess) { fprintf(stderr, "kernel_launch: memset failed\n"); return; }
    Args a{};
    for (int i = 0; i < 21; ++i) a.in[i] = (const float*)d_in[i];
    a.out = (float*)d_out; a.ws = (unsigned char*)d_ws; a.qmask = 7;
#if N_LAUNCHES == 1
    a.ph_lo = 0; a.ph_hi = NPHASE;
    void* args[] = {&a};
    hipError_t e = hipLaunchCooperativeKernel((const void*)fwd_kernel, dim3(grid), dim3(NTHREADS), args, LDS_BYTES, stream);
    if (e != hipSuccess) fprintf(stderr, "cooperative launch failed: %s (grid %d)\n", hipGetErrorString(e), grid);
#else
    for (int p = 0; p < NPHASE; ++p) { a.ph_lo = p; a.ph_hi = p + 1; a.qmask = 7; hipLaunchKernelGGL(fwd_kernel, dim3(grid), dim3(NTHREADS), LDS_BYTES, stream, a);
#ifdef PROBE_REPEAT
        if (p == PROBE_REPEAT) { (void)hipMemsetAsync((char*)d_ws + WS_CTL, 0, CTL_ZERO_BYTES, stream);
#ifdef PROBE_QMASK
            a.qmask = PROBE_QMASK;
#endif
            hipLaunchKernelGGL(fwd_kernel, dim3(grid), dim3(NTHREADS), LDS_BYTES, stream, a); }
#endif
    }
#endif
}
```

Baseline: 855.9 us.

## Fuse conv and attention mixer GEMMs into one K=1024 GEMM plus several rewrites

The conv-pointwise and attention-output projections become a single GEMM over a concatenated [CS|AO] activation and a concatenated weight. A mid-K hook applies the conv gate, and the sigmoid gates are refactored so that mix = (gc*conv + attn)*ga. This removes a second GEMM pass and the read-modify-write of MIX. The diff also rewrites the prompt attention unit (transposed LDS reads for V, global-to-LDS loads), adds conv weight staging reuse across conv units, and batches the row loads in the rmsnorm and prep loops for more memory-level parallelism. Many separate changes are bundled, which raises correctness and register-pressure risk.

```diff
diff --git a/kernel.hip b/kernel.hip
--- a/kernel.hip
+++ b/kernel.hip
@@ -42,7 +42,7 @@
 
 __device__ __forceinline__ unsigned cvt_pk_bf16(float lo, float hi) { unsigned r; asm volatile("v_cvt_pk_bf16_f32 %0, %1, %2" : "=v"(r) : "v"(lo), "v"(hi)); return r; }
 typedef float f32x2 __attribute__((ext_vector_type(2)));
-template <class Epi, class Sched, bool ALIGN_EPI = false, bool SP2 = false>
+template <class Epi, class Sched, bool ALIGN_EPI = false, bool SP2 = false, bool MIDHOOK = false>
 __device__ __forceinline__ void gemm_phase(PG8_LAS unsigned char* lds, const Gemm g, const Sched& S, const Epi& E) {
     const int tid = threadIdx.x, wid = __builtin_amdgcn_readfirstlane(tid >> 6), lane = tid & 63, wr = wid >> 2, wc = wid & 3, fr = lane & 15, fq = lane >> 4;
     const int K = g.K, nt = K / BK;
@@ -98,6 +98,7 @@
         const bool has_next = S.next(ui + 1, nxt);
         const char* nA = has_next ? (const char*)g.A + (size_t)nxt.pm * tstep : cA; const char* nB = has_next ? (const char*)g.Bt + (size_t)nxt.pn * tstep : cB;
         for (int t = 0; t < nt; t += 2) {
+            if constexpr (MIDHOOK) { if (t == nt / 2) E.mid(acc, cur, wr, wc, fr, fq); }
             const bool last = (t == nt - 2);
             const char* a1 = cA + (size_t)(t + 1) * kstep;
             const char* a2 = last ? nA : cA + (size_t)(t + 2) * kstep; const char* b2 = last ? nB : cB + (size_t)(t + 2) * kstep;
@@ -197,18 +198,38 @@
                             *(f32x4*)d = v0; *(f32x4*)(d + 4) = v1; }
                     }
                 } else {
-                    bf16_t* B = pn < 14 ? GC : GA;
-#pragma unroll
-                    for (int bj = 0; bj < 2; ++bj) {
-                        const int col = ((pn - 10) & 3) * 256 + bj * HALF + cl; const f32x4 v0 = acc[ai][bj][m][0] * rs, v1 = acc[ai][bj][m][1] * rs;
-                        *(u32x4*)(B + (size_t)row * DM + col) = pack8(sigm4(v0), sigm4(v1)); }
+                    const f32x4 c0 = acc[ai][0][m][0] * rs, c1 = acc[ai][0][m][1] * rs, t0 = acc[ai][1][m][0] * rs, t1 = acc[ai][1][m][1] * rs;
+                    f32x4 e0, e1;
+#pragma unroll
+                    for (int j = 0; j < 4; ++j) { e0[j] = fminf(__expf(-t0[j]), 1e30f); e1[j] = fminf(__expf(-t1[j]), 1e30f); }
+                    f32x4 s0, s1;
+#pragma unroll
+                    for (int j = 0; j < 4; ++j) { s0[j] = __builtin_amdgcn_rcpf(1.0f + e0[j]); s1[j] = __builtin_amdgcn_rcpf(1.0f + e1[j]); }
+                    const size_t o = (size_t)row * DM + 128 * (pn - 10) + cl;
+                    *(u32x4*)(GC + o) = pack8(sigm4(c0) * (e0 + 1.0f), sigm4(c1) * (e1 + 1.0f));
+                    *(u32x4*)(GA + o) = pack8(s0, s1);
                 }
             }
     }
 };
-template <bool ADD> struct EpiMix {
+struct EpiMixF {
     static constexpr bool PERM = true, AFTER_DRAIN = false;
-    const bf16_t* G; bf16_t* MIX;
+    const bf16_t *GC, *GA; bf16_t* MIX;
+    __device__ __forceinline__ void mid(f32x4 (&acc)[2][2][4][2], const Unit& u, int wr, int wc, int fr, int fq) const {
+        asm volatile("" : "+v"(fr));
+        const int row0 = u.pm * BM + wr * 64 + fr, col0 = u.pn * BM + wc * 32 + 8 * fq;
+#pragma unroll
+        for (int ai = 0; ai < 2; ++ai)
+#pragma unroll
+            for (int m = 0; m < 4; ++m) {
+                const size_t ro = (size_t)(row0 + ai * HALF + m * 16) * DM + col0;
+#pragma unroll
+                for (int bj = 0; bj < 2; ++bj) {
+                    f32x4 c0, c1; unpack8(*(const u32x4*)(GC + ro + bj * HALF), c0, c1);
+                    acc[ai][bj][m][0] *= c0; acc[ai][bj][m][1] *= c1; }
+                asm volatile("" ::: "memory");
+            }
+    }
     __device__ __forceinline__ void operator()(const f32x4 (&acc)[2][2][4][2], const Unit& u, int wr, int wc, int fr, int fq) const {
         const int row0 = u.pm * BM + wr * 64 + fr, col0 = u.pn * BM + wc * 32 + 8 * fq;
 #pragma unroll
@@ -218,10 +239,8 @@
                 const size_t ro = (size_t)(row0 + ai * HALF + m * 16) * DM + col0;
 #pragma unroll
                 for (int bj = 0; bj < 2; ++bj) {
-                    f32x4 g0, g1; unpack8(*(const u32x4*)(G + ro + bj * HALF), g0, g1);
-                    f32x4 v0 = acc[ai][bj][m][0] * g0, v1 = acc[ai][bj][m][1] * g1;
-                    if (ADD) { f32x4 o0, o1; unpack8(*(const u32x4*)(MIX + ro + bj * HALF), o0, o1); v0 += o0; v1 += o1; }
-                    *(u32x4*)(MIX + ro + bj * HALF) = pack8(v0, v1); }
+                    f32x4 g0, g1; unpack8(*(const u32x4*)(GA + ro + bj * HALF), g0, g1);
+                    *(u32x4*)(MIX + ro + bj * HALF) = pack8(acc[ai][bj][m][0] * g0, acc[ai][bj][m][1] * g1); }
             }
     }
 };
@@ -381,14 +400,14 @@
 
 
 constexpr size_t MiB = 1u << 20;
-constexpr size_t WS_CTL = 0, WS_WIN = 1 * MiB, WS_WPW = 10 * MiB, WS_WAO = 11 * MiB, WS_WOUT = 12 * MiB, WS_WGU = 14 * MiB, WS_WDN = 25 * MiB, WS_RSTD = 31 * MiB,
+constexpr size_t WS_CTL = 0, WS_WIN = 1 * MiB, WS_WMIX = 10 * MiB  , WS_WOUT = 12 * MiB, WS_WGU = 14 * MiB, WS_WDN = 25 * MiB, WS_RSTD = 31 * MiB,
                  WS_SS = 32 * MiB, WS_SS2 = 34 * MiB, WS_CBP = 36 * MiB, WS_CBS = 37 * MiB, WS_XB = 40 * MiB, WS_CU = 73 * MiB, WS_Q = 90 * MiB, WS_K = 107 * MiB, WS_V = 124 * MiB,
-                 WS_GC = 141 * MiB, WS_GA = 174 * MiB, WS_CS = 207 * MiB, WS_AO = 224 * MiB, WS_MIX = 241 * MiB, WS_H = 274 * MiB, WS_HB = 340 * MiB, WS_ACT = 373 * MiB, WS_END = 464 * MiB;
+                 WS_GC = 141 * MiB, WS_GA = 174 * MiB, WS_CSAO = 207 * MiB  , WS_MIX = 241 * MiB, WS_H = 274 * MiB, WS_HB = 340 * MiB, WS_ACT = 373 * MiB, WS_END = 464 * MiB;
 constexpr int CBS_PITCH = 4160;
 
 struct Args { const float* in[21]; float* out; unsigned char* ws; int ph_lo, ph_hi, qmask, pad; };
 
-__device__ __forceinline__ void transpose_item(const float* W, int N, int K, int src_col0, int k0, bf16* WT, int dst_row0, const float* gk, LAS float* scr, int lane) {
+__device__ __forceinline__ void transpose_item(const float* W, int N, int K, int src_col0, int k0, bf16* WT, int dst_row0, const float* gk, LAS float* scr, int lane, int dko = 0) {
     float tmp[32];
     const float* wp = W + (size_t)(k0 + (lane >> 5)) * N + src_col0 + (lane & 31);
 #pragma unroll
@@ -402,7 +421,7 @@
 #pragma unroll
     for (int j = 0; j < 4; ++j) { const int n = (lane >> 3) + 8 * j; const LAS float* s = scr + (8 * c) * 33 + n;
         u32x4 o; o.x = cvtpk(s[0 * 33] * g0[0], s[1 * 33] * g0[1]); o.y = cvtpk(s[2 * 33] * g0[2], s[3 * 33] * g0[3]); o.z = cvtpk(s[4 * 33] * g1[0], s[5 * 33] * g1[1]); o.w = cvtpk(s[6 * 33] * g1[2], s[7 * 33] * g1[3]);
-        *(u32x4*)(WT + (size_t)(dst_row0 + n) * K + k0 + 8 * c) = o; }
+        *(u32x4*)(WT + (size_t)(dst_row0 + n) * K + dko + k0 + 8 * c) = o; }
     asm volatile("s_waitcnt lgkmcnt(0)" ::: "memory");
 }
 
@@ -412,17 +431,21 @@
     if (blockIdx.x == 0 && threadIdx.x == 0) __hip_atomic_store((unsigned*)(ws + WS_CTL), 0u, __ATOMIC_RELAXED, __HIP_MEMORY_SCOPE_AGENT);
     LAS float* gwf = (LAS float*)lds;
     { const float* win = a.in[7]; const float* g = a.in[6];
-      for (int e = threadIdx.x; e < 8 * DM; e += NTHREADS) { const int k = e >> 3, h = e & 7; gwf[h * DM + k] = win[(size_t)k * DIN + 2560 + h] * g[k]; } }
+      float tv[16], gv[16];
+#pragma unroll
+      for (int i = 0; i < 16; ++i) { const int e = threadIdx.x + NTHREADS * i, k = e >> 3, h = e & 7; tv[i] = win[(size_t)k * DIN + 2560 + h]; gv[i] = g[k]; }
+#pragma unroll
+      for (int i = 0; i < 16; ++i) { const int e = threadIdx.x + NTHREADS * i, k = e >> 3, h = e & 7; gwf[h * DM + k] = tv[i] * gv[i]; } }
     LAS float* scr = (LAS float*)(lds + 32768 + wave * 8448);
     constexpr int I_IN = (DM / 64) * (NIN / 32), I_PW = (DC / 64) * (DM / 32), I_AO = (DA / 64) * (DM / 32), I_OUT = (DM / 64) * (DM / 32), I_GU = (DM / 64) * (NGU / 32), I_DN = (DFF / 64) * (DM / 32);
     constexpr int NITEMS = I_IN + I_PW + I_AO + I_OUT + I_GU + I_DN;
     for (int it = gw; it < NITEMS; it += NGW) {
         int r = it;
         if (r < I_IN) { const int nblk = NIN / 32, kb = r / nblk, nb = r % nblk, n = 32 * nb; int src;
-            if (n < 1024) { const int pn = n >> 8, rr = n & 255; src = rr < 128 ? 128 * pn + rr : 512 + 128 * pn + (rr - 128); } else if (n < 2560) src = n; else src = n + 8;
+            if (n < 1024) { const int pn = n >> 8, rr = n & 255; src = rr < 128 ? 128 * pn + rr : 512 + 128 * pn + (rr - 128); } else if (n < 2560) src = n; else { const int pn = n >> 8, rr = n & 255, ch0 = 128 * (pn - 10); src = rr < 128 ? 2568 + ch0 + rr : 3592 + ch0 + (rr - 128); }
             transpose_item(a.in[7], DIN, DM, src, 64 * kb, (bf16*)(ws + WS_WIN), n, a.in[6], scr, lane); continue; } r -= I_IN;
-        if (r < I_PW) { const int nblk = DM / 32, kb = r / nblk, nb = r % nblk; transpose_item(a.in[13], DM, DC, 32 * nb, 64 * kb, (bf16*)(ws + WS_WPW), 32 * nb, nullptr, scr, lane); continue; } r -= I_PW;
-        if (r < I_AO) { const int nblk = DM / 32, kb = r / nblk, nb = r % nblk; transpose_item(a.in[14], DM, DA, 32 * nb, 64 * kb, (bf16*)(ws + WS_WAO), 32 * nb, nullptr, scr, lane); continue; } r -= I_AO;
+        if (r < I_PW) { const int nblk = DM / 32, kb = r / nblk, nb = r % nblk; transpose_item(a.in[13], DM, DM, 32 * nb, 64 * kb, (bf16*)(ws + WS_WMIX), 32 * nb, nullptr, scr, lane, 0); continue; } r -= I_PW;
+        if (r < I_AO) { const int nblk = DM / 32, kb = r / nblk, nb = r % nblk; transpose_item(a.in[14], DM, DM, 32 * nb, 64 * kb, (bf16*)(ws + WS_WMIX), 32 * nb, nullptr, scr, lane, DC); continue; } r -= I_AO;
         if (r < I_OUT) { const int nblk = DM / 32, kb = r / nblk, nb = r % nblk; transpose_item(a.in[15], DM, DM, 32 * nb, 64 * kb, (bf16*)(ws + WS_WOUT), 32 * nb, nullptr, scr, lane); continue; } r -= I_OUT;
         if (r < I_GU) { const int nblk = NGU / 32, kb = r / nblk, nb = r % nblk, n = 32 * nb, pn = n >> 8, rr = n & 255;
             const float* src = rr < 128 ? a.in[17] : a.in[18]; const int sc = rr < 128 ? 128 * pn + rr : 128 * pn + (rr - 128);
@@ -431,28 +454,38 @@
     }
     __syncthreads();
     float* rstd = (float*)(ws + WS_RSTD); bf16* XB = (bf16*)(ws + WS_XB); const float* bfv = a.in[8];
-    for (int m = gw; m < MT; m += NGW) {
-        const float* xrow = (m < MP) ? a.in[0] + (size_t)m * DM : a.in[1] + (size_t)(m - MP) * DM;
-        const f32x4* xr = (const f32x4*)xrow + lane;
-        f32x4 v[4]; float s = 0.f;
-#pragma unroll
-        for (int j = 0; j < 4; ++j) { v[j] = xr[64 * j]; s += (v[j].x * v[j].x + v[j].y * v[j].y) + (v[j].z * v[j].z + v[j].w * v[j].w); }
-        const float rs = 1.0f / sqrtf(wave_sum(s) * (1.0f / DM) + 1e-6f);
-        unsigned long long* o8 = (unsigned long long*)(XB + (size_t)m * DM) + lane;
-#pragma unroll
-        for (int j = 0; j < 4; ++j) o8[64 * j] = (unsigned long long)cvtpk(v[j].x, v[j].y) | ((unsigned long long)cvtpk(v[j].z, v[j].w) << 32);
-        float f[8];
-#pragma unroll
-        for (int h = 0; h < 8; ++h) { float acc = 0.f;
-#pragma unroll
-            for (int j = 0; j < 4; ++j) { const f32x4 w = *(const LAS f32x4*)(gwf + h * DM + 4 * lane + 256 * j); acc += (v[j].x * w.x + v[j].y * w.y) + (v[j].z * w.z + v[j].w * w.w); }
-            f[h] = wave_sum(acc); }
-        float fl = f[0];
-#pragma unroll
-        for (int h = 1; h < 8; ++h) fl = (lane == h) ? f[h] : fl;
-        if (lane == 0) rstd[m] = rs;
-        if (lane < 8) { const float z = fl * rs + bfv[lane]; const float lf = fminf(z, 0.f) - log1pf(expf(-fabsf(z)));
-            float* dst = (m < MP) ? a.out + OFF_LFP + (size_t)m * NH + lane : a.out + OFF_LFS + (size_t)(m - MP) * NH + lane; *dst = lf; }
+    for (int m0 = gw; m0 < MT; m0 += 2 * NGW) {
+        f32x4 vv[2][4];
+#pragma unroll
+        for (int q = 0; q < 2; ++q) { const int m = m0 + q * NGW;
+            if (m < MT) { const float* xrow = (m < MP) ? a.in[0] + (size_t)m * DM : a.in[1] + (size_t)(m - MP) * DM; const f32x4* xr = (const f32x4*)xrow + lane;
+#pragma unroll
+                for (int j = 0; j < 4; ++j) vv[q][j] = xr[64 * j]; } else {
+#pragma unroll
+                for (int j = 0; j < 4; ++j) vv[q][j] = (f32x4){0.f, 0.f, 0.f, 0.f}; } }
+#pragma unroll
+        for (int q = 0; q < 2; ++q) { const int m = m0 + q * NGW;
+            if (m < MT) {
+                f32x4 v[4]; float s = 0.f;
+#pragma unroll
+                for (int j = 0; j < 4; ++j) { v[j] = vv[q][j]; s += (v[j].x * v[j].x + v[j].y * v[j].y) + (v[j].z * v[j].z + v[j].w * v[j].w); }
+                const float rs = 1.0f / sqrtf(wave_sum(s) * (1.0f / DM) + 1e-6f);
+                unsigned long long* o8 = (unsigned long long*)(XB + (size_t)m * DM) + lane;
+#pragma unroll
+                for (int j = 0; j < 4; ++j) o8[64 * j] = (unsigned long long)cvtpk(v[j].x, v[j].y) | ((unsigned long long)cvtpk(v[j].z, v[j].w) << 32);
+                float f[8];
+#pragma unroll
+                for (int h = 0; h < 8; ++h) { float acc = 0.f;
+#pragma unroll
+                    for (int j = 0; j < 4; ++j) { const f32x4 w = *(const LAS f32x4*)(gwf + h * DM + 4 * lane + 256 * j); acc += (v[j].x * w.x + v[j].y * w.y) + (v[j].z * w.z + v[j].w * w.w); }
+                    f[h] = wave_sum(acc); }
+                float fl = f[0];
+#pragma unroll
+                for (int h = 1; h < 8; ++h) fl = (lane == h) ? f[h] : fl;
+                if (lane == 0) rstd[m] = rs;
+                if (lane < 8) { const float z = fl * rs + bfv[lane]; const float lf = fminf(z, 0.f) - log1pf(expf(-fabsf(z)));
+                    float* dst = (m < MP) ? a.out + OFF_LFP + (size_t)m * NH + lane : a.out + OFF_LFS + (size_t)(m - MP) * NH + lane; *dst = lf; }
+            } }
     }
 }
 
@@ -488,6 +521,10 @@
 namespace att {
 __device__ __forceinline__ int crow(int r, int hi) { return (r & 3) + 8 * (r >> 2) + 4 * hi; }
 #define SBAR() __builtin_amdgcn_sched_barrier(0)
+__device__ __forceinline__ void glds16(const void* gsrc, unsigned lds_dst) { unsigned keep;
+    asm volatile("s_mov_b32 %0, m0\n\ts_mov_b32 m0, %2\n\ts_nop 0\n\tglobal_load_lds_dwordx4 %1, off\n\ts_mov_b32 m0, %0" : "=&s"(keep) : "v"(gsrc), "s"(lds_dst) : "memory"); }
+__device__ __forceinline__ void glds4(const void* gsrc, unsigned lds_dst) { unsigned keep;
+    asm volatile("s_mov_b32 %0, m0\n\ts_mov_b32 m0, %2\n\ts_nop 0\n\tglobal_load_lds_dword %1, off\n\ts_mov_b32 m0, %0" : "=&s"(keep) : "v"(gsrc), "s"(lds_dst) : "memory"); }
 __device__ __forceinline__ void qkt(f32x16& p0, f32x16& p1, const LAS unsigned char* Kslot, const bf16x8* qr, int r32, int hi) {
     const LAS unsigned char* kb = Kslot + hi * 1024 + r32 * 16;
     f32x16 z = {};
@@ -602,8 +639,66 @@
     pv(o, vb + 8192, __builtin_bit_cast(bf16x8, pw0), __builtin_bit_cast(bf16x8, pw1), __builtin_bit_cast(bf16x8, pw2), __builtin_bit_cast(bf16x8, pw3));
 }
 
-constexpr int PL_K = 0, PL_V = 32768, PL_B = 65536, PL_WS = 66560, PL_OST = 69632;
-__device__ __forceinline__ void prompt_unit(int b, int h, int qb, const bf16* Q, const bf16* K, const bf16* V, const float* CB, bf16* O, ldsp lds) {
+typedef short v4i16_t __attribute__((ext_vector_type(4)));
+typedef float f32x2 __attribute__((ext_vector_type(2)));
+__device__ __forceinline__ s16x4 vtr(const LAS unsigned char* p) { return __builtin_bit_cast(s16x4, __builtin_amdgcn_ds_read_tr16_b64_v4i16((LAS v4i16_t*)p)); }
+#define VFRAG(lo, hi) ((bf16x8){lo[0], lo[1], lo[2], lo[3], hi[0], hi[1], hi[2], hi[3]})
+#define SM_MAX1(x0, x1) do { mA_ = fmaxf(fmaxf(x0[0], x0[1]), x1[0]); mB_ = fmaxf(fmaxf(x0[2], x0[3]), x1[1]); mA_ = fmaxf(fmaxf(mA_, x1[2]), x1[3]); \
+        _Pragma("unroll") for (int r = 4; r < 8; r += 4) { mA_ = fmaxf(fmaxf(mA_, x0[r]), x0[r + 1]); mB_ = fmaxf(fmaxf(mB_, x0[r + 2]), x0[r + 3]); mA_ = fmaxf(fmaxf(mA_, x1[r]), x1[r + 1]); mB_ = fmaxf(fmaxf(mB_, x1[r + 2]), x1[r + 3]); } } while (0)
+#define SM_MAX2(x0, x1) do { _Pragma("unroll") for (int r = 8; r < 16; r += 4) { mA_ = fmaxf(fmaxf(mA_, x0[r]), x0[r + 1]); mB_ = fmaxf(fmaxf(mB_, x0[r + 2]), x0[r + 3]); mA_ = fmaxf(fmaxf(mA_, x1[r]), x1[r + 1]); mB_ = fmaxf(fmaxf(mB_, x1[r + 2]), x1[r + 3]); } \
+        float m_ = fmaxf(mA_, mB_); { auto rr = __builtin_amdgcn_permlane32_swap(__float_as_uint(m_), __float_as_uint(m_), false, false); m_ = fmaxf(__uint_as_float(rr[0]), __uint_as_float(rr[1])); } \
+        mn_ = fmaxf(m_run, m_); f_ = __builtin_amdgcn_exp2f(m_run - mn_); m_run = mn_; l_run *= f_; if (hi == 0) wsf[r32] = f_; mn2_ = (f32x2){mn_, mn_}; s2_ = (f32x2){0.f, 0.f}; } while (0)
+#define SM_EXP8(XX, base) do { _Pragma("unroll") for (int r = (base); r < (base) + 8; r += 2) { f32x2 t_ = (f32x2){XX[r], XX[r + 1]} - mn2_; t_[0] = __builtin_amdgcn_exp2f(t_[0]); t_[1] = __builtin_amdgcn_exp2f(t_[1]); XX[r] = t_[0]; XX[r + 1] = t_[1]; s2_ += t_; } } while (0)
+#define SM_PACK(x0, x1, w0, w1, w2, w3) do { l_run += s2_[0] + s2_[1]; _Pragma("unroll") for (int j = 0; j < 4; ++j) { w0[j] = cvtpk(x0[2 * j], x0[2 * j + 1]); w1[j] = cvtpk(x0[8 + 2 * j], x0[9 + 2 * j]); w2[j] = cvtpk(x1[2 * j], x1[2 * j + 1]); w3[j] = cvtpk(x1[8 + 2 * j], x1[9 + 2 * j]); } \
+        _Pragma("unroll") for (int i = 0; i < 4; ++i) fv_[i] = *(const LAS f32x4*)(wsf + 8 * i + 4 * hi); } while (0)
+#define SM_RESC() do { _Pragma("unroll") for (int i = 0; i < 4; ++i) _Pragma("unroll") for (int j = 0; j < 4; ++j) { o[0][4 * i + j] *= fv_[i][j]; o[1][4 * i + j] *= fv_[i][j]; } } while (0)
+#define MF(acc, A, B) acc = __builtin_amdgcn_mfma_f32_32x32x16_bf16(A, B, acc, 0, 0, 0)
+__device__ __forceinline__ void step2p(const LAS unsigned char* K0, const LAS unsigned char* V0, const LAS float* bs, const bf16x8* qr, int lane, int r32, int hi, float& m_run, float& l_run, f32x16* o, LAS float* wsf) {
+    f32x16 a0, a1, b0, b1;
+    qkt_b(a0, a1, K0, bs, qr, r32, hi);
+    bf16x8 kf[8];
+    { const LAS unsigned char* kb = K0 + 8192 + hi * 1024 + r32 * 16;
+#pragma unroll
+      for (int d0 = 0; d0 < 4; ++d0) { kf[2 * d0] = *(const LAS bf16x8*)(kb + d0 * 2048); kf[2 * d0 + 1] = *(const LAS bf16x8*)(kb + d0 * 2048 + 512); }
+#pragma unroll
+      for (int i = 0; i < 4; ++i) { const f32x4 c0 = *(const LAS f32x4*)(bs + 64 + 8 * i + 4 * hi), c1 = *(const LAS f32x4*)(bs + 96 + 8 * i + 4 * hi);
+#pragma unroll
+          for (int j = 0; j < 4; ++j) { b0[4 * i + j] = c0[j]; b1[4 * i + j] = c1[j]; } } }
+    float mA_, mB_, mn_, f_; f32x2 mn2_, s2_; f32x4 fv_[4]; u32x4 pw0, pw1, pw2, pw3;
+    SBAR();
+    MF(b0, kf[0], qr[0]); SM_MAX1(a0, a1); SBAR();
+    MF(b1, kf[1], qr[0]); SM_MAX2(a0, a1); SBAR();
+    MF(b0, kf[2], qr[1]); SM_EXP8(a0, 0); SBAR();
+    MF(b1, kf[3], qr[1]); SM_EXP8(a0, 8); SBAR();
+    MF(b0, kf[4], qr[2]); SM_EXP8(a1, 0); SBAR();
+    MF(b1, kf[5], qr[2]); SM_EXP8(a1, 8); SBAR();
+    MF(b0, kf[6], qr[3]); SM_PACK(a0, a1, pw0, pw1, pw2, pw3); SBAR();
+    MF(b1, kf[7], qr[3]); SM_RESC(); SBAR();
+    const LAS unsigned char* vp = V0 + vbase(lane, hi);
+    s16x4 vlo[8], vhi[8];
+#pragma unroll
+    for (int i = 0; i < 8; ++i) { vlo[i] = vtr(vp + (i >> 2) * 4096 + (i & 3) * 1024); vhi[i] = vtr(vp + (i >> 2) * 4096 + (i & 3) * 1024 + 512); }
+    const bf16x8 pa0 = __builtin_bit_cast(bf16x8, pw0), pa1 = __builtin_bit_cast(bf16x8, pw1), pa2 = __builtin_bit_cast(bf16x8, pw2), pa3 = __builtin_bit_cast(bf16x8, pw3);
+    SBAR();
+    MF(o[0], pa0, VFRAG(vlo[0], vhi[0])); SM_MAX1(b0, b1); SBAR();
+    MF(o[1], pa0, VFRAG(vlo[4], vhi[4])); SM_MAX2(b0, b1); SBAR();
+    MF(o[0], pa1, VFRAG(vlo[1], vhi[1])); SM_EXP8(b0, 0); SBAR();
+    MF(o[1], pa1, VFRAG(vlo[5], vhi[5])); SM_EXP8(b0, 8); SBAR();
+    MF(o[0], pa2, VFRAG(vlo[2], vhi[2])); SM_EXP8(b1, 0); SBAR();
+    MF(o[1], pa2, VFRAG(vlo[6], vhi[6])); SM_EXP8(b1, 8); SBAR();
+    MF(o[0], pa3, VFRAG(vlo[3], vhi[3])); SM_PACK(b0, b1, pw0, pw1, pw2, pw3); SBAR();
+    MF(o[1], pa3, VFRAG(vlo[7], vhi[7])); SBAR();
+    SM_RESC();
+    const LAS unsigned char* vq = vp + 8192;
+#pragma unroll
+    for (int i = 0; i < 8; ++i) { vlo[i] = vtr(vq + (i >> 2) * 4096 + (i & 3) * 1024); vhi[i] = vtr(vq + (i >> 2) * 4096 + (i & 3) * 1024 + 512); }
+    const bf16x8 pb0 = __builtin_bit_cast(bf16x8, pw0), pb1 = __builtin_bit_cast(bf16x8, pw1), pb2 = __builtin_bit_cast(bf16x8, pw2), pb3 = __builtin_bit_cast(bf16x8, pw3);
+    MF(o[0], pb0, VFRAG(vlo[0], vhi[0])); MF(o[1], pb0, VFRAG(vlo[4], vhi[4])); MF(o[0], pb1, VFRAG(vlo[1], vhi[1])); MF(o[1], pb1, VFRAG(vlo[5], vhi[5]));
+    MF(o[0], pb2, VFRAG(vlo[2], vhi[2])); MF(o[1], pb2, VFRAG(vlo[6], vhi[6])); MF(o[0], pb3, VFRAG(vlo[3], vhi[3])); MF(o[1], pb3, VFRAG(vlo[7], vhi[7]));
+}
+
+constexpr int PL_K = 0, PL_V = 49152, PL_B = 98304, PL_WS = 99840, PL_OST = 102400;
+__device__ __forceinline__ void prompt_unit(int b, int h, int qb, const bf16* Q, const bf16* K, const bf16* V, const float* CB, bf16* O, ldsp lds, int variant) {
     int tid_ = threadIdx.x; asm volatile("" : "+v"(tid_));
     const int tid = tid_, lane = tid & 63, r32 = lane & 31, hi = lane >> 5; const int wid = __builtin_amdgcn_readfirstlane(tid >> 6);
     const size_t rowbase = (size_t)b * SEQ; const int q0 = qb * 256;
@@ -613,31 +708,37 @@
     const bf16* ksrc = Kh + (size_t)lane * DA + wid * 8;
     const bf16* vsrc = Vh + (size_t)(16 * (wid & 3) + (lane >> 2)) * DA + (wid >> 2) * 32 + (lane & 3) * 8;
     const int NT2 = (q0 + 256) / 128;
+    const unsigned ldsu = (unsigned)(uintptr_t)lds;
 #define DMA_STEP(t, slot) do { _Pragma("unroll") for (int sub_ = 0; sub_ < 2; ++sub_) { \
-        __builtin_amdgcn_global_load_lds((const unsigned*)(ksrc + (size_t)(2 * (t) + sub_) * 64 * DA), (LAS unsigned*)(lds + PL_K + (slot) * 16384 + sub_ * 8192 + wid * 1024), 16, 0, 0); \
-        __builtin_amdgcn_global_load_lds((const unsigned*)(vsrc + (size_t)(2 * (t) + sub_) * 64 * DA), (LAS unsigned*)(lds + PL_V + (slot) * 16384 + sub_ * 8192 + wid * 1024), 16, 0, 0); } \
-        if (wid < 2) __builtin_amdgcn_global_load_lds((const unsigned*)(cb + (2 * (t) + wid) * 64 + lane), (LAS unsigned*)(lds + PL_B + (slot) * 512 + wid * 256), 4, 0, 0); } while (0)
+        glds16(ksrc + (size_t)(2 * (t) + sub_) * 64 * DA, (unsigned)__builtin_amdgcn_readfirstlane(ldsu + PL_K + (slot) * 16384 + sub_ * 8192 + wid * 1024)); \
+        glds16(vsrc + (size_t)(2 * (t) + sub_) * 64 * DA, (unsigned)__builtin_amdgcn_readfirstlane(ldsu + PL_V + (slot) * 16384 + sub_ * 8192 + wid * 1024)); } \
+        if (wid < 2) glds4(cb + (2 * (t) + wid) * 64 + lane, (unsigned)__builtin_amdgcn_readfirstlane(ldsu + PL_B + (slot) * 512 + wid * 256)); } while (0)
+    bf16x8 qr[4];
+#pragma unroll
+    for (int d0 = 0; d0 < 4; ++d0) qr[d0] = *(const bf16x8*)(Qw + (size_t)r32 * DA + d0 * 16 + hi * 8);
+    __builtin_amdgcn_s_waitcnt(0x0F70);
+    asm volatile("" ::: "memory");
     DMA_STEP(0, 0);
-    bf16x8 qr[4];
-#pragma unroll
-    for (int d0 = 0; d0 < 4; ++d0) qr[d0] = *(const bf16x8*)(Qw + (size_t)r32 * DA + d0 * 16 + hi * 8);
+    if (NT2 > 1) DMA_STEP(1, 1);
     float m_run = -1e30f, l_run = 0.f; f32x16 o[2]; o[0] = f32x16{}; o[1] = f32x16{};
     LAS float* wsf = (LAS float*)(lds + PL_WS + wid * 256);
     const int lds0 = (int)(unsigned)(uintptr_t)lds;
     const int vb0 = lds0 + PL_V + vbase(lane, hi);
     const int qrel = wid * 32 + r32;
+    int slot = 0;
     for (int t = 0; t < NT2; ++t) {
-        BLOCK_BAR();
-        const int slot = t & 1;
-        if (t + 1 < NT2) DMA_STEP(t + 1, slot ^ 1);
+        if (t + 1 < NT2) { if (wid < 2) asm volatile("s_waitcnt vmcnt(5) lgkmcnt(0)\n\ts_barrier" ::: "memory"); else asm volatile("s_waitcnt vmcnt(4) lgkmcnt(0)\n\ts_barrier" ::: "memory"); }
+        else BLOCK_BAR();
+        if (t + 2 < NT2 && variant != 3) { const int s2 = slot == 0 ? 2 : slot - 1; DMA_STEP(t + 2, s2); }
         const int jb2 = t - (NT2 - 2);
-        if (jb2 < 0) step2(lds + PL_K + slot * 16384, vb0 + slot * 16384, (const LAS float*)(lds + PL_B + slot * 512), qr, r32, hi, m_run, l_run, o, wsf);
+        if (variant == 2) { } else if (jb2 < 0) step2p(lds + PL_K + slot * 16384, lds + PL_V + slot * 16384, (const LAS float*)(lds + PL_B + slot * 512), qr, lane, r32, hi, m_run, l_run, o, wsf);
         else {
 #pragma unroll
             for (int sub = 0; sub < 2; ++sub) { const int js = 2 * jb2 + sub;
                 if (64 * js <= wid * 32 + 31)
                     tile_core(lds + PL_K + slot * 16384 + sub * 8192, vb0 + slot * 16384 + sub * 8192, (const LAS float*)(lds + PL_B + slot * 512 + sub * 256), qr, true, 64 * js, qrel, r32, hi, m_run, l_run, o, wsf); }
         }
+        slot = slot == 2 ? 0 : slot + 1;
     }
 #undef DMA_STEP
     { auto rr = __builtin_amdgcn_permlane32_swap(__float_as_uint(l_run), __float_as_uint(l_run), false, false); l_run = __uint_as_float(rr[0]) + __uint_as_float(rr[1]); }
@@ -646,7 +747,7 @@
     float rli[16];
 #pragma unroll
     for (int r = 0; r < 16; ++r) rli[r] = 1.0f / wsf[32 + crow(r, hi)];
-    bf16* Ow = O + (rowbase + q0 + wid * 32) * DA + h * HD;
+    bf16* Ow = O + (rowbase + q0 + wid * 32) * DM + h * HD;
     { LAS bf16* stg = (LAS bf16*)(lds + PL_OST + wid * 4096);
 #pragma unroll
       for (int r = 0; r < 16; ++r) { const int orow = crow(r, hi);
@@ -654,7 +755,7 @@
           for (int d0 = 0; d0 < 2; ++d0) { const float v = o[d0][r] * rli[r]; stg[orow * 64 + d0 * 32 + r32] = (bf16)(cvtpk(v, v) & 0xffffu); } }
       asm volatile("s_waitcnt lgkmcnt(0)" ::: "memory");
 #pragma unroll
-      for (int i = 0; i < 4; ++i) { const int row = i * 8 + (lane >> 3), ch = lane & 7; const u32x4 v = *(const LAS u32x4*)(stg + row * 64 + ch * 8); *(u32x4*)(Ow + (size_t)row * DA + ch * 8) = v; } }
+      for (int i = 0; i < 4; ++i) { const int row = i * 8 + (lane >> 3), ch = lane & 7; const u32x4 v = *(const LAS u32x4*)(stg + row * 64 + ch * 8); *(u32x4*)(Ow + (size_t)row * DM + ch * 8) = v; } }
     BLOCK_BAR();
 }
 
@@ -663,7 +764,7 @@
     int tid_ = threadIdx.x; asm volatile("" : "+v"(tid_));
     const int tid = tid_, lane = tid & 63, r32 = lane & 31, hi = lane >> 5; const int wid = __builtin_amdgcn_readfirstlane(tid >> 6);
     unsigned char* ws = a.ws;
-    const bf16* Q = (const bf16*)(ws + WS_Q); const bf16* Kn = (const bf16*)(ws + WS_K); const bf16* Vn = (const bf16*)(ws + WS_V); bf16* O = (bf16*)(ws + WS_AO);
+    const bf16* Q = (const bf16*)(ws + WS_Q); const bf16* Kn = (const bf16*)(ws + WS_K); const bf16* Vn = (const bf16*)(ws + WS_V); bf16* O = (bf16*)(ws + WS_CSAO) + DC;
     const float* cbs = (const float*)(ws + WS_CBS) + (size_t)(b * NH + h) * CBS_PITCH;
     const size_t srow = (size_t)MP + (size_t)b * DS;
     const float* ck = a.in[2] + ((size_t)b * PAST * NH + h) * HD; const float* cv = a.in[3] + ((size_t)b * PAST * NH + h) * HD;
@@ -741,32 +842,42 @@
     { const int q = tid >> 4, d = (tid & 15) * 4; f32x4 acc = {0.f, 0.f, 0.f, 0.f};
 #pragma unroll
       for (int w = 0; w < 8; ++w) acc += *(const LAS f32x4*)(lds + w * 16384 + (q * 64 + d) * 4);
-      u32x2 wv; wv.x = cvtpk(acc.x, acc.y); wv.y = cvtpk(acc.z, acc.w); *(u32x2*)(O + (srow + q) * DA + h * HD + d) = wv; }
+      u32x2 wv; wv.x = cvtpk(acc.x, acc.y); wv.y = cvtpk(acc.z, acc.w); *(u32x2*)(O + (srow + q) * DM + h * HD + d) = wv; }
     BLOCK_BAR();
 }
 #undef SBAR
 }
 
-__device__ __forceinline__ void conv_unit(int u, const Args& a, ldsp lds) {
+__device__ __forceinline__ void conv_unit(int u, const Args& a, ldsp lds, bool w_staged) {
     int tid_ = threadIdx.x; asm volatile("" : "+v"(tid_));
     const int tid = tid_, lane = tid & 63; const int wid = __builtin_amdgcn_readfirstlane(tid >> 6);
-    unsigned char* ws = a.ws; const bf16* CU = (const bf16*)(ws + WS_CU); bf16* CS = (bf16*)(ws + WS_CS);
+    unsigned char* ws = a.ws; const bf16* CU = (const bf16*)(ws + WS_CU); bf16* CS = (bf16*)(ws + WS_CSAO);
     const float* wdw = a.in[9]; const float* bdw = a.in[10]; const float* lng = a.in[11]; const float* lnb = a.in[12];
     asm volatile("" : "+s"(wdw), "+s"(bdw), "+s"(lng), "+s"(lnb));
     const int row0 = 32 * u, rw = row0 + 4 * wid, cA = 4 * lane, cB = 256 + 4 * lane;
     LAS f32x4* W4 = (LAS f32x4*)lds;
-    for (int e = tid; e < (CW + 6) * (DC / 4); e += NTHREADS) { const int j = (e >> 7) - 3; f32x4 v = {0.f, 0.f, 0.f, 0.f}; if (j >= 0 && j < CW) v = ((const f32x4*)wdw)[e - 3 * (DC / 4)]; W4[e] = v; }
     constexpr int XOFF = (CW + 6) * DC * 4;
     LAS u32x4* X4 = (LAS u32x4*)(lds + XOFF);
-    if (row0 < MP) { const int t0 = (row0 & (SEQ - 1)) - 30;
-        for (int e = tid; e < 62 * 64; e += NTHREADS) { const int r = e >> 6; u32x4 v = {0u, 0u, 0u, 0u};
-            if (t0 + r >= 0) v = *(const u32x4*)(CU + (size_t)(row0 - 30 + r) * DC + (e & 63) * 8);
-            X4[e] = v; } }
-    else { const int b = (row0 - MP) >> 5; const float* st = a.in[5] + (size_t)b * 30 * DC;
-        for (int e = tid; e < 62 * 64; e += NTHREADS) { const int r = e >> 6; u32x4 v;
-            if (r >= 30) v = *(const u32x4*)(CU + (size_t)(row0 - 30 + r) * DC + (e & 63) * 8);
-            else { const float* p = st + (size_t)r * DC + (e & 63) * 8; v = pg8::pack8(*(const f32x4*)p, *(const f32x4*)(p + 4)); }
-            X4[e] = v; } }
+    {
+        f32x4 wreg[8]; u32x4 xreg[8];
+#pragma unroll
+        for (int k = 0; k < 8; ++k) { const int e = tid + NTHREADS * k; wreg[k] = (f32x4){0.f, 0.f, 0.f, 0.f}; if (!w_staged && e < CW * (DC / 4)) wreg[k] = ((const f32x4*)wdw)[e]; }
+        if (row0 < MP) { const int t0 = (row0 & (SEQ - 1)) - 30;
+#pragma unroll
+            for (int k = 0; k < 8; ++k) { const int e = tid + NTHREADS * k, r = e >> 6; xreg[k] = (u32x4){0u, 0u, 0u, 0u};
+                if (e < 62 * 64 && t0 + r >= 0) xreg[k] = *(const u32x4*)(CU + (size_t)(row0 - 30 + r) * DC + (e & 63) * 8); } }
+        else { const int b = (row0 - MP) >> 5; const float* st = a.in[5] + (size_t)b * 30 * DC;
+#pragma unroll
+            for (int k = 0; k < 8; ++k) { const int e = tid + NTHREADS * k, r = e >> 6; xreg[k] = (u32x4){0u, 0u, 0u, 0u};
+                if (e < 62 * 64) { if (r >= 30) xreg[k] = *(const u32x4*)(CU + (size_t)(row0 - 30 + r) * DC + (e & 63) * 8);
+                    else { const float* p = st + (size_t)r * DC + (e & 63) * 8; xreg[k] = pg8::pack8(*(const f32x4*)p, *(const f32x4*)(p + 4)); } } } }
+#pragma unroll
+        for (int k = 0; k < 8; ++k) { const int e = tid + NTHREADS * k; if (!w_staged && e < CW * (DC / 4)) W4[e + 3 * (DC / 4)] = wreg[k]; }
+#pragma unroll
+        for (int k = 0; k < 2; ++k) { const int e = tid + NTHREADS * k; if (!w_staged && e < 768) W4[e < 384 ? e : (CW + 3) * (DC / 4) + (e - 384)] = (f32x4){0.f, 0.f, 0.f, 0.f}; }
+#pragma unroll
+        for (int k = 0; k < 8; ++k) { const int e = tid + NTHREADS * k; if (e < 62 * 64) X4[e] = xreg[k]; }
+    }
     const f32x4 biasA = *(const f32x4*)(bdw + cA), biasB = *(const f32x4*)(bdw + cB);
     f32x4 accA[4], accB[4], wA[4], wB[4];
 #pragma unroll
@@ -794,7 +905,7 @@
         const float rs = 1.0f / sqrtf(var + 1e-5f);
         f32x4 y0 = v0 * rs * gA + bA, y1 = v1 * rs * gB + bB;
         y0 = y0 * pg8::sigm4(y0); y1 = y1 * pg8::sigm4(y1);
-        bf16* o = CS + (size_t)(rw + r) * DC;
+        bf16* o = CS + (size_t)(rw + r) * DM;
         *(u32x2*)(o + cA) = (u32x2){cvtpk(y0[0], y0[1]), cvtpk(y0[2], y0[3])}; *(u32x2*)(o + cB) = (u32x2){cvtpk(y1[0], y1[1]), cvtpk(y1[2], y1[3])}; }
     BLOCK_BAR();
 }
@@ -803,30 +914,31 @@
 __device__ __forceinline__ void queue_phase(const Args& a, ldsp lds) {
     unsigned char* ws = a.ws; unsigned* ctr = (unsigned*)(ws + WS_CTL);
     volatile LAS unsigned* qw = (volatile LAS unsigned*)(lds + LDS_QW);
+    bool w_staged = false;
     for (;;) {
         if (threadIdx.x == 0) qw[0] = __hip_atomic_fetch_add(ctr, 1u, __ATOMIC_RELAXED, __HIP_MEMORY_SCOPE_AGENT);
         __syncthreads();
         const int id = (int)qw[0];
         __syncthreads();
         if (id >= NU_TOTAL) break;
-        if (id < NU_SAMPLE) { if (a.qmask & 1) att::sample_unit(id >> 3, id & 7, a, lds); }
+        if (id < NU_SAMPLE) { if (a.qmask & 1) { att::sample_unit(id >> 3, id & 7, a, lds); w_staged = false; } }
         else if (id < NU_SAMPLE + NU_PROMPT) { if (a.qmask & 2) { const int j = id - NU_SAMPLE, qb = 15 - (j >> 5), bh = j & 31;
-            att::prompt_unit(bh >> 3, bh & 7, qb, (const bf16*)(ws + WS_Q), (const bf16*)(ws + WS_K), (const bf16*)(ws + WS_V), (const float*)(ws + WS_CBP), (bf16*)(ws + WS_AO), lds); } }
-        else if (a.qmask & 4) conv_unit(id - NU_SAMPLE - NU_PROMPT, a, lds);
+            att::prompt_unit(bh >> 3, bh & 7, qb, (const bf16*)(ws + WS_Q), (const bf16*)(ws + WS_K), (const bf16*)(ws + WS_V), (const float*)(ws + WS_CBP), a.pad ? (bf16*)(ws + 470 * MiB) : (bf16*)(ws + WS_CSAO) + DC, lds, a.pad); w_staged = false; } }
+        else if (a.qmask & 4) { conv_unit(id - NU_SAMPLE - NU_PROMPT, a, lds, w_staged); w_staged = true; }
     }
 }
 
 constexpr int SG_PITCH = 68;
-template <int K> __device__ __forceinline__ void sg_accum(const bf16* A, const bf16* Bt, int row0, int col0, int wave, int lane, f32x4 (&acc)[2][4]) {
+template <int K, int LDA = K, int LDB = K> __device__ __forceinline__ void sg_accum(const bf16* A, const bf16* Bt, int row0, int col0, int wave, int lane, f32x4 (&acc)[2][4]) {
     const int fr = lane & 15, fq = lane >> 4;
-    const bf16* ap = A + (size_t)(row0 + fr) * K + 8 * fq; const bf16* bp = Bt + (size_t)(col0 + fr) * K + 8 * fq;
+    const bf16* ap = A + (size_t)(row0 + fr) * LDA + 8 * fq; const bf16* bp = Bt + (size_t)(col0 + fr) * LDB + 8 * fq;
 #pragma unroll 2
     for (int ks = wave; ks < K / 32; ks += 8) {
         bf16x8 av[2], bv[4];
 #pragma unroll
-        for (int mi = 0; mi < 2; ++mi) av[mi] = *(const bf16x8*)(ap + (size_t)mi * 16 * K + ks * 32);
-#pragma unroll
-        for (int ni = 0; ni < 4; ++ni) bv[ni] = *(const bf16x8*)(bp + (size_t)ni * 16 * K + ks * 32);
+        for (int mi = 0; mi < 2; ++mi) av[mi] = *(const bf16x8*)(ap + (size_t)mi * 16 * LDA + ks * 32);
+#pragma unroll
+        for (int ni = 0; ni < 4; ++ni) bv[ni] = *(const bf16x8*)(bp + (size_t)ni * 16 * LDB + ks * 32);
 #pragma unroll
         for (int mi = 0; mi < 2; ++mi)
 #pragma unroll
@@ -856,13 +968,13 @@
     for (int u = blockIdx.x; u < 256; u += gridDim.x) {
         const int row0 = MP + 32 * (u >> 4), col0 = 64 * (u & 15);
         f32x4 acc[2][4]; SG_ZERO(acc);
-        sg_accum<DC>((const bf16*)(ws + WS_CS), (const bf16*)(ws + WS_WPW), row0, col0, wave, lane, acc);
+        sg_accum<DC, DM, DM>((const bf16*)(ws + WS_CSAO), (const bf16*)(ws + WS_WMIX), row0, col0, wave, lane, acc);
         const f32x4 r1 = sg_reduce(lds, acc, wave, lane, tid);
         SG_ZERO(acc);
-        sg_accum<DA>((const bf16*)(ws + WS_AO), (const bf16*)(ws + WS_WAO), row0, col0, wave, lane, acc);
+        sg_accum<DA, DM, DM>((const bf16*)(ws + WS_CSAO) + DC, (const bf16*)(ws + WS_WMIX) + DC, row0, col0, wave, lane, acc);
         const f32x4 r2 = sg_reduce(lds, acc, wave, lane, tid);
         const size_t o = (size_t)(row0 + (tid >> 4)) * DM + col0 + 4 * (tid & 15);
-        st_bf4((bf16*)(ws + WS_MIX) + o, bf4((const bf16*)(ws + WS_GC) + o) * r1 + bf4((const bf16*)(ws + WS_GA) + o) * r2);
+        st_bf4((bf16*)(ws + WS_MIX) + o, (bf4((const bf16*)(ws + WS_GC) + o) * r1 + r2) * bf4((const bf16*)(ws + WS_GA) + o));
     }
 }
 __device__ __forceinline__ void small_out(const Args& a, ldsp lds, int wave, int lane) {
@@ -900,12 +1012,21 @@
     f32x4 gv[4];
 #pragma unroll
     for (int j = 0; j < 4; ++j) gv[j] = ((const f32x4*)g)[lane + 64 * j];
-    for (int m = gw; m < MT; m += NGW) {
-        const float part = (lane < 16) ? SS2[(size_t)m * 16 + lane] : 0.f;
-        const float rs = 1.0f / sqrtf(wave_sum(part) * (1.0f / DM) + 1e-6f);
-        f32x4* yr = (f32x4*)(a.out + (size_t)m * DM) + lane;
-#pragma unroll
-        for (int j = 0; j < 4; ++j) { const f32x4 v = yr[64 * j]; yr[64 * j] = v * rs * gv[j]; }
+    for (int m0 = gw; m0 < MT; m0 += 4 * NGW) {
+        f32x4 v[4][4]; float part[4];
+#pragma unroll
+        for (int q = 0; q < 4; ++q) { const int m = m0 + q * NGW;
+            if (m < MT) { part[q] = (lane < 16) ? SS2[(size_t)m * 16 + lane] : 0.f; const f32x4* yr = (const f32x4*)(a.out + (size_t)m * DM) + lane;
+#pragma unroll
+                for (int j = 0; j < 4; ++j) v[q][j] = yr[64 * j]; } else { part[q] = 0.f;
+#pragma unroll
+                for (int j = 0; j < 4; ++j) v[q][j] = (f32x4){0.f, 0.f, 0.f, 0.f}; } }
+#pragma unroll
+        for (int q = 0; q < 4; ++q) { const int m = m0 + q * NGW;
+            const float rs = 1.0f / sqrtf(wave_sum(part[q]) * (1.0f / DM) + 1e-6f);
+            if (m < MT) { f32x4* yr = (f32x4*)(a.out + (size_t)m * DM) + lane;
+#pragma unroll
+                for (int j = 0; j < 4; ++j) yr[64 * j] = v[q][j] * rs * gv[j]; } }
     }
 }
 
@@ -954,13 +1075,9 @@
 #endif
     if (IN(3)) for (int rep_ = 0; rep_ < REP3; ++rep_) {
         if (rep_) xcd_barrier(bar);
-        { pg8::Gemm g{(const bf16*)(ws + WS_CS), (const bf16*)(ws + WS_WPW), MP, DM, DC}; pg8::StaticOrder S; S.init(MP, DM, G, c);
-          pg8::EpiMix<false> E{(const bf16*)(ws + WS_GC), (bf16*)(ws + WS_MIX)};
-          pg8::gemm_phase<pg8::EpiMix<false>, pg8::StaticOrder, true, true>(lds, g, S, E); }
-        asm volatile("s_waitcnt vmcnt(0)" ::: "memory"); __syncthreads();
-        { pg8::Gemm g{(const bf16*)(ws + WS_AO), (const bf16*)(ws + WS_WAO), MP, DM, DA}; pg8::StaticOrder S; S.init(MP, DM, G, c);
-          pg8::EpiMix<true> E{(const bf16*)(ws + WS_GA), (bf16*)(ws + WS_MIX)};
-          pg8::gemm_phase<pg8::EpiMix<true>, pg8::StaticOrder, true, true>(lds, g, S, E); }
+        { pg8::Gemm g{(const bf16*)(ws + WS_CSAO), (const bf16*)(ws + WS_WMIX), MP, DM, DM}; pg8::StaticOrder S; S.init(MP, DM, G, c);
+          pg8::EpiMixF E{(const bf16*)(ws + WS_GC), (const bf16*)(ws + WS_GA), (bf16*)(ws + WS_MIX)};
+          pg8::gemm_phase<pg8::EpiMixF, pg8::StaticOrder, true, true, true>(lds, g, S, E); }
         small_mix(a, lds, wave, lane);
     }
     SEAM(3);
@@ -1030,12 +1147,15 @@
     hipError_t e = hipLaunchCooperativeKernel((const void*)fwd_kernel, dim3(grid), dim3(NTHREADS), args, LDS_BYTES, stream);
     if (e != hipSuccess) fprintf(stderr, "cooperative launch failed: %s (grid %d)\n", hipGetErrorString(e), grid);
 #else
-    for (int p = 0; p < NPHASE; ++p) { a.ph_lo = p; a.ph_hi = p + 1; a.qmask = 7; hipLaunchKernelGGL(fwd_kernel, dim3(grid), dim3(NTHREADS), LDS_BYTES, stream, a);
+    for (int p = 0; p < NPHASE; ++p) { a.ph_lo = p; a.ph_hi = p + 1; a.qmask = 7; a.pad = 0; hipLaunchKernelGGL(fwd_kernel, dim3(grid), dim3(NTHREADS), LDS_BYTES, stream, a);
 #ifdef PROBE_REPEAT
         if (p == PROBE_REPEAT) { (void)hipMemsetAsync((char*)d_ws + WS_CTL, 0, CTL_ZERO_BYTES, stream);
 #ifdef PROBE_QMASK
             a.qmask = PROBE_QMASK;
 #endif
+#ifdef PROBE_VARIANT
+            a.pad = PROBE_VARIANT;
+#endif
             hipLaunchKernelGGL(fwd_kernel, dim3(grid), dim3(NTHREADS), LDS_BYTES, stream, a); }
 #endif
     }
```

After: 845.0 us. No clear change (-1.3%).
